# Kernel optimization log

Hardware: AMD Instinct MI355X
Metric: run time of the kernel (lower is better)

## Reference

```python
"""Hybrid YOCO-style decoder trunk: DEPTH//2 chunked causal gMLP (spatial-gating) layers, then DEPTH-DEPTH//2 multi-head latent attention layers that all read one shared K/V.

Shared K/V: the compressed latent, the rotary key, and the per-head keys and values are computed once from the residual stream after the last gMLP layer.
Conditioning: every sub-layer (and the shared K/V path) is modulated by an adaLN shift/scale, and each residual add uses an adaLN gate from c.

Inputs:  x (BATCH, SEQ, D_MODEL) float32, c (BATCH, D_MODEL) float32, plus the weights.
Output:  (BATCH, SEQ, D_MODEL).
"""
import jax, jax.numpy as jnp
from jax import lax

D_MODEL = 2048
BATCH = 4
SEQ = 8192
DEPTH = 4

N_A_LAYERS = DEPTH // 2
N_B_LAYERS = DEPTH - N_A_LAYERS
GM_WIDTH = 2 * D_MODEL
GM_GROUPS = 16
GM_GROUP_DIM = GM_WIDTH // GM_GROUPS
CHUNK = 128
N_HEADS = 16
QK_NOPE_DIM = 128
QK_ROPE_DIM = 64
V_HEAD_DIM = 128
Q_LORA_RANK = 512
KV_LORA_RANK = 512
ATTN_WIDTH = N_HEADS * V_HEAD_DIM
ROPE_THETA = 10000.0
Q_BLOCK = 128
EPS = 1e-6


def rms_norm(x, g):
    xf = x.astype(jnp.float32)
    y = xf * lax.rsqrt(jnp.mean(xf * xf, axis=-1, keepdims=True) + EPS)
    return (y * g.astype(jnp.float32)).astype(x.dtype)


def layer_norm(x, g, b):
    xf = x.astype(jnp.float32)
    mu = jnp.mean(xf, axis=-1, keepdims=True)
    xc = xf - mu
    y = xc * lax.rsqrt(jnp.mean(xc * xc, axis=-1, keepdims=True) + EPS)
    return (y * g.astype(jnp.float32) + b.astype(jnp.float32)).astype(x.dtype)


def ada_mod(c, w, b):
    return (jax.nn.silu(c) @ w + b)[:, None, :]


def rope_tables(seq_len):
    pos = jnp.arange(seq_len, dtype=jnp.float32)
    inv_freq = ROPE_THETA ** (-jnp.arange(0, QK_ROPE_DIM, 2, dtype=jnp.float32) / QK_ROPE_DIM)
    ang = pos[:, None] * inv_freq[None, :]
    return jnp.cos(ang), jnp.sin(ang)


def apply_rope(x, cos, sin):
    xf = x.astype(jnp.float32)
    x1, x2 = jnp.split(xf, 2, axis=-1)
    return jnp.concatenate([x1 * cos - x2 * sin, x2 * cos + x1 * sin], axis=-1).astype(x.dtype)


def gmlp_mixer(h, w_in, ln_g, ln_b, w_s, b_s, w_out):
    B, S, _ = h.shape
    u, v, z = jnp.split(h @ w_in, 3, axis=-1)
    u = jax.nn.gelu(u)
    v = layer_norm(jax.nn.gelu(v), ln_g, ln_b)
    causal = jnp.tril(jnp.ones((CHUNK, CHUNK), dtype=bool))
    ws = jnp.where(causal, w_s, 0.0).astype(v.dtype)
    vc = v.reshape(B, S // CHUNK, CHUNK, GM_GROUPS, GM_GROUP_DIM)
    mixed = jnp.einsum('gts,bnsgc->bntgc', ws, vc) + b_s.T[None, None, :, :, None].astype(v.dtype)
    y = u * mixed.reshape(B, S, GM_WIDTH) * jax.nn.silu(z)
    return y @ w_out


def mla_shared_kv(h, w_dkv, g_kva, w_ukv, g_kn, g_kr, cos, sin):
    B, S, _ = h.shape
    c_kv, k_r = jnp.split(h @ w_dkv, [KV_LORA_RANK], axis=-1)
    c_kv = rms_norm(c_kv, g_kva)
    kv = (c_kv @ w_ukv).reshape(B, S, N_HEADS, QK_NOPE_DIM + V_HEAD_DIM)
    k_nope, v = jnp.split(kv, [QK_NOPE_DIM], axis=-1)
    k_nope = rms_norm(k_nope, g_kn)
    k_rope = apply_rope(rms_norm(k_r, g_kr), cos, sin)
    return k_nope, k_rope, v


def causal_block_attention(q_nope, q_rope, k_nope, k_rope, v):
    B, S, H, _ = q_nope.shape
    nb = S // Q_BLOCK
    scale = (QK_NOPE_DIM + QK_ROPE_DIM) ** -0.5
    qn = q_nope.reshape(B, nb, Q_BLOCK, H, QK_NOPE_DIM).transpose(1, 0, 2, 3, 4)
    qr = q_rope.reshape(B, nb, Q_BLOCK, H, QK_ROPE_DIM).transpose(1, 0, 2, 3, 4)
    k_pos = jnp.arange(S)

    def block(args):
        qn_b, qr_b, i = args
        s = (jnp.einsum('bqhd,bkhd->bhqk', qn_b, k_nope)
             + jnp.einsum('bqhr,bkr->bhqk', qr_b, k_rope)).astype(jnp.float32) * scale
        q_pos = i * Q_BLOCK + jnp.arange(Q_BLOCK)
        s = jnp.where(k_pos[None, :] <= q_pos[:, None], s, -jnp.inf)
        p = jax.nn.softmax(s, axis=-1).astype(v.dtype)
        return jnp.einsum('bhqk,bkhd->bqhd', p, v)

    o = lax.map(block, (qn, qr, jnp.arange(nb)))
    return o.transpose(1, 0, 2, 3, 4).reshape(B, S, H, V_HEAD_DIM)


def mla_mixer(h, k_nope, k_rope, v, w_in, g_qa, w_uq, g_qn, g_qr, w_out, cos, sin):
    B, S, _ = h.shape
    c_q, z = jnp.split(h @ w_in, [Q_LORA_RANK], axis=-1)
    q = (rms_norm(c_q, g_qa) @ w_uq).reshape(B, S, N_HEADS, QK_NOPE_DIM + QK_ROPE_DIM)
    q_nope, q_rope = jnp.split(q, [QK_NOPE_DIM], axis=-1)
    q_nope = rms_norm(q_nope, g_qn)
    q_rope = apply_rope(rms_norm(q_rope, g_qr), cos[:, None, :], sin[:, None, :])
    o = causal_block_attention(q_nope, q_rope, k_nope, k_rope, v)
    y = o.reshape(B, S, ATTN_WIDTH) * jax.nn.silu(z)
    return y @ w_out


def setup_inputs(seed: int = 0) -> dict:
    key = jax.random.key(seed)
    ks = iter(jax.random.split(key, 32))
    D = D_MODEL

    def nrm(shape, std):
        return std * jax.random.normal(next(ks), shape, jnp.float32)

    return {
        "x": nrm((BATCH, SEQ, D), 1.0),
        "c": nrm((BATCH, D), 1.0),
        "ada_w": nrm((DEPTH, D, 3 * D), 0.5 * D ** -0.5),
        "ada_b": nrm((DEPTH, 3 * D), 0.02),
        "norm_g": 1.0 + nrm((DEPTH, D), 0.02),
        "a_w_in": nrm((N_A_LAYERS, D, 3 * GM_WIDTH), D ** -0.5),
        "a_ln_g": 1.0 + nrm((N_A_LAYERS, GM_WIDTH), 0.02),
        "a_ln_b": nrm((N_A_LAYERS, GM_WIDTH), 0.02),
        "a_w_s": nrm((N_A_LAYERS, GM_GROUPS, CHUNK, CHUNK), CHUNK ** -0.5),
        "a_b_s": 1.0 + nrm((N_A_LAYERS, GM_GROUPS, CHUNK), 0.1),
        "a_w_out": nrm((N_A_LAYERS, GM_WIDTH, D), GM_WIDTH ** -0.5),
        "kv_ada_w": nrm((D, 2 * D), 0.5 * D ** -0.5),
        "kv_ada_b": nrm((2 * D,), 0.02),
        "kv_norm_g": 1.0 + nrm((D,), 0.02),
        "kv_w_dkv": nrm((D, KV_LORA_RANK + QK_ROPE_DIM), D ** -0.5),
        "kv_g_kva": 1.0 + nrm((KV_LORA_RANK,), 0.02),
        "kv_w_ukv": nrm((KV_LORA_RANK, N_HEADS * (QK_NOPE_DIM + V_HEAD_DIM)), KV_LORA_RANK ** -0.5),
        "kv_g_kn": 1.0 + nrm((QK_NOPE_DIM,), 0.02),
        "kv_g_kr": 1.0 + nrm((QK_ROPE_DIM,), 0.02),
        "b_w_in": nrm((N_B_LAYERS, D, Q_LORA_RANK + ATTN_WIDTH), D ** -0.5),
        "b_g_qa": 1.0 + nrm((N_B_LAYERS, Q_LORA_RANK), 0.02),
        "b_w_uq": nrm((N_B_LAYERS, Q_LORA_RANK, N_HEADS * (QK_NOPE_DIM + QK_ROPE_DIM)), Q_LORA_RANK ** -0.5),
        "b_g_qn": 1.0 + nrm((N_B_LAYERS, QK_NOPE_DIM), 0.02),
        "b_g_qr": 1.0 + nrm((N_B_LAYERS, QK_ROPE_DIM), 0.02),
        "b_w_out": nrm((N_B_LAYERS, ATTN_WIDTH, D), ATTN_WIDTH ** -0.5),
    }


def reference(x, c, ada_w, ada_b, norm_g, a_w_in, a_ln_g, a_ln_b, a_w_s, a_b_s, a_w_out,
              kv_ada_w, kv_ada_b, kv_norm_g, kv_w_dkv, kv_g_kva, kv_w_ukv, kv_g_kn, kv_g_kr,
              b_w_in, b_g_qa, b_w_uq, b_g_qn, b_g_qr, b_w_out):
    cos, sin = rope_tables(x.shape[1])
    k_nope = k_rope = v = None
    for i in range(DEPTH):
        if i == N_A_LAYERS:
            kv_shift, kv_scale = jnp.split(ada_mod(c, kv_ada_w, kv_ada_b), 2, axis=-1)
            h_kv = rms_norm(x, kv_norm_g) * (1.0 + kv_scale) + kv_shift
            k_nope, k_rope, v = mla_shared_kv(h_kv, kv_w_dkv, kv_g_kva, kv_w_ukv, kv_g_kn, kv_g_kr, cos, sin)
        shift, scale, gate = jnp.split(ada_mod(c, ada_w[i], ada_b[i]), 3, axis=-1)
        h = rms_norm(x, norm_g[i]) * (1.0 + scale) + shift
        if i < N_A_LAYERS:
            out = gmlp_mixer(h, a_w_in[i], a_ln_g[i], a_ln_b[i], a_w_s[i], a_b_s[i], a_w_out[i])
        else:
            j = i - N_A_LAYERS
            out = mla_mixer(h, k_nope, k_rope, v, b_w_in[j], b_g_qa[j], b_w_uq[j], b_g_qn[j],
                            b_g_qr[j], b_w_out[j], cos, sin)
        x = x + gate * out
    return x
```

## Files before the change

### kernel.hip

```cpp
#include <hip/hip_runtime.h>
#include <hip/hip_cooperative_groups.h>
#include <cstdio>
#include <cstdint>
namespace cg = cooperative_groups;

#ifndef PHSEL
#define PHSEL 0xFFFF
#endif
#ifndef MK_SINGLE
#define MK_SINGLE 1
#endif

typedef unsigned short bf16_t;
typedef short bf16x8 __attribute__((ext_vector_type(8)));
typedef float f32x2 __attribute__((ext_vector_type(2)));
typedef float f32x4 __attribute__((ext_vector_type(4)));
typedef float f32x16 __attribute__((ext_vector_type(16)));
typedef unsigned u32x4 __attribute__((ext_vector_type(4)));
typedef unsigned u32x2 __attribute__((ext_vector_type(2)));
#define LAS __attribute__((address_space(3)))

constexpr int T = 32768, DM = 2048, SEQ = 8192, NBATCH = 4;
constexpr int GMW = 4096;
constexpr float EPS = 1e-6f;
constexpr float QSCALE = 0.07216878364870322f * 1.4426950408889634f;

constexpr size_t WS_MOD = 0;
constexpr size_t WS_KVMOD = WS_MOD + 4ull * 4 * 6144 * 4;
constexpr size_t WS_COS = WS_KVMOD + 4ull * 4096 * 4;
constexpr size_t WS_SIN = WS_COS + 8192ull * 32 * 4;
constexpr size_t WS_WINA = WS_SIN + 8192ull * 32 * 4;
constexpr size_t WS_WOUTA = WS_WINA + 2ull * 12288 * 2048 * 2;
constexpr size_t WS_WDKV = WS_WOUTA + 2ull * 2048 * 4096 * 2;
constexpr size_t WS_WKN = WS_WDKV + 768ull * 2048 * 2;
constexpr size_t WS_WV = WS_WKN + 2048ull * 512 * 2;
constexpr size_t WS_WINB = WS_WV + 2048ull * 512 * 2;
constexpr size_t WS_WUQ = WS_WINB + 2ull * 2560 * 2048 * 2;
constexpr size_t WS_WOUTB = WS_WUQ + 2ull * 3072 * 512 * 2;
constexpr size_t WS_ACT = WS_WOUTB + 2ull * 2048 * 2048 * 2;
constexpr size_t WA_H = WS_ACT;
constexpr size_t WA_P = WA_H + (size_t)T * 2048 * 2;
constexpr size_t WA_GV = WA_P + (size_t)T * 4096 * 2;
constexpr size_t WA_STATS = WA_GV + (size_t)T * 4096 * 2;
constexpr size_t WA_END = WA_STATS + (size_t)T * 64 * 2 * 4;
constexpr size_t WB_H = WS_ACT;
constexpr size_t WB_HKV = WB_H + (size_t)T * 2048 * 2;
constexpr size_t WB_Q = WS_ACT;
constexpr size_t WB_CKV = WB_HKV + (size_t)T * 2048 * 2;
constexpr size_t WB_CQ = WB_CKV + (size_t)T * 512 * 2;
constexpr size_t WB_KRAW = WB_CQ + (size_t)T * 512 * 2;
constexpr size_t WB_KROPE = WB_KRAW + (size_t)T * 64 * 4;
constexpr size_t WB_SSQKV = WB_KROPE + (size_t)T * 64 * 2;
constexpr size_t WB_SSQQ = WB_SSQKV + (size_t)T * 8 * 4;
constexpr size_t WB_Z = WB_SSQQ + (size_t)T * 8 * 4;
constexpr size_t WB_KN = WB_Z + (size_t)T * 2048 * 2;
constexpr size_t WB_VT = WB_KN + (size_t)T * 2048 * 2;
constexpr size_t WB_END = WB_VT + (size_t)T * 2048 * 2;
constexpr size_t WS_NEED = WA_END > WB_END ? WA_END : WB_END;
static_assert(WS_NEED <= (1ull << 30), "workspace");

constexpr int LDS_BYTES = 131072;

__device__ __forceinline__ unsigned cvt_pk_bf16(float lo, float hi) { unsigned r; asm volatile("v_cvt_pk_bf16_f32 %0, %1, %2" : "=v"(r) : "v"(lo), "v"(hi)); return r; }
__device__ __forceinline__ float bf2f(unsigned short v) { return __uint_as_float(((unsigned)v) << 16); }
__device__ __forceinline__ float bflo(unsigned w) { return __uint_as_float(w << 16); }
__device__ __forceinline__ float bfhi(unsigned w) { return __uint_as_float(w & 0xffff0000u); }
__device__ __forceinline__ float gelu_f(float x) {
    const float u = x * (1.0f + 0.044715f * x * x);
    const float e = __builtin_amdgcn_exp2f(-2.302208198f * u);
    return x * __builtin_amdgcn_rcpf(1.0f + e);
}
__device__ __forceinline__ float silu_f(float x) { const float e = __builtin_amdgcn_exp2f(-1.4426950408889634f * x); return x * __builtin_amdgcn_rcpf(1.0f + e); }
__device__ __forceinline__ u32x4 pack8f(const float* r) { u32x4 o = {cvt_pk_bf16(r[0], r[1]), cvt_pk_bf16(r[2], r[3]), cvt_pk_bf16(r[4], r[5]), cvt_pk_bf16(r[6], r[7])}; return o; }

template <class Tp> __device__ __forceinline__ Tp* uniform_ptr(Tp* p) { const unsigned long long v = (unsigned long long)p; const unsigned lo = __builtin_amdgcn_readfirstlane((unsigned)v), hi = __builtin_amdgcn_readfirstlane((unsigned)(v >> 32)); return (Tp*)(((unsigned long long)hi << 32) | lo); }
__device__ __forceinline__ float x32_sum(float v) { auto rr = __builtin_amdgcn_permlane32_swap(__float_as_uint(v), __float_as_uint(v), false, false); return __uint_as_float(rr[0]) + __uint_as_float(rr[1]); }
__device__ __forceinline__ float x32_max(float v) { auto rr = __builtin_amdgcn_permlane32_swap(__float_as_uint(v), __float_as_uint(v), false, false); return fmaxf(__uint_as_float(rr[0]), __uint_as_float(rr[1])); }

namespace pg8 {
constexpr int BM = 256, BK = 64, HALF = 128, HTB = HALF * BK * 2, STAGE_BYTES = 8 * HTB, NXCD = 8, WGM = 8;
__host__ __device__ __forceinline__ int lds_byte(int r, int c) { const int st = (r >> 4) * 2 + (c >> 5), rr = r & 15, cc = c & 31, ob = rr * 64 + cc * 2; return st * 1024 + (ob ^ (((ob >> 9) & 1) << 5)); }
__host__ __device__ __forceinline__ void stage_rc(int b, int& R, int& C) { const int st = b / 1024, sb = b % 1024, swz = sb ^ (((sb >> 9) & 1) << 5); R = (st >> 1) * 16 + swz / 64; C = (st & 1) * 32 + (swz % 64) / 2; }
__host__ __device__ __forceinline__ int perm32(int rho) { const int n = rho >> 4, i = rho & 15; return 8 * (i >> 2) + 4 * n + (i & 3); }
struct Unit { int pm, pn; };
struct Gemm { const bf16_t* A; const bf16_t* Bt; int M, N, K; };
struct StaticOrder {
    int nM, nN, nwg, G, c;
    __host__ __device__ void init(int M, int N, int G_, int c_) { nM = M / BM; nN = N / BM; nwg = nM * nN; G = G_; c = c_; }
    __host__ __device__ bool next(int i, Unit& u) const {
        const long L = (long)i * G + c; if (L >= nwg) return false;
        int wgid = (int)L; { const int q = nwg / NXCD, r = nwg % NXCD, xcd = wgid % NXCD, off = wgid / NXCD; wgid = (xcd < r ? xcd * (q + 1) : r * (q + 1) + (xcd - r) * q) + off; }
        const int nig = WGM * nN, gid = wgid / nig, fm = gid * WGM, gsz = (nM - fm) < WGM ? (nM - fm) : WGM;
        u.pm = fm + ((wgid % nig) % gsz); u.pn = (wgid % nig) / gsz; return true;
    }
    __device__ __forceinline__ void a_ready(const Unit&) const {}
    __device__ __forceinline__ void done(const Unit&) const {}
};

template <class Epi, class Sched>
__device__ __forceinline__ void gemm_phase(const int TID, LAS unsigned char* lds, const Gemm g, const Sched& S, const Epi& E) {
    const int tid = TID, wid = __builtin_amdgcn_readfirstlane(tid >> 6), lane = tid & 63, wr = wid >> 2, wc = wid & 3, fr = lane & 15, fq = lane >> 4;
    const int K = g.K, nt = K / BK;
    unsigned voffA[2], voffB[2];
#pragma unroll
    for (int i = 0; i < 2; ++i) { int R, C; stage_rc(tid * 16 + i * 8192, R, C); const int Rb = Epi::PERM ? ((R & ~31) + perm32(R & 31)) : R;
        voffA[i] = (unsigned)(R * K + C) * 2u; voffB[i] = (unsigned)(Rb * K + C) * 2u; }
    const size_t kstep = (size_t)(BK * 2);
    const size_t hstep = (size_t)HALF * K * 2;
    const size_t tstep = 2 * hstep;
    const unsigned ldsw = (unsigned)wid * 1024u;
    const int aoff = lds_byte(wr * 64 + fr, fq * 8), boff = lds_byte(wc * 32 + fr, fq * 8);
#define PG8_SA(b, h) (((b) * 2 + (h)) * HTB)
#define PG8_SB(b, h) ((4 + (b) * 2 + (h)) * HTB)
#define PG8_STAGE(bufoff, gbase, voff) do { _Pragma("unroll") for (int _i = 0; _i < 2; ++_i) \
        __builtin_amdgcn_global_load_lds((const unsigned*)((const char*)(gbase) + (voff)[_i]), (LAS unsigned*)(lds + (bufoff) + ldsw + _i * 8192), 16, 0, 0); } while (0)
#define PG8_LDA(dst, b, h) do { _Pragma("unroll") for (int m = 0; m < 4; ++m) _Pragma("unroll") for (int k = 0; k < 2; ++k) dst[m][k] = *(const LAS bf16x8*)(lds + PG8_SA(b, h) + aoff + m * 2048 + k * 1024); } while (0)
#define PG8_LDB(dst, b, h) do { _Pragma("unroll") for (int n = 0; n < 2; ++n) _Pragma("unroll") for (int k = 0; k < 2; ++k) dst[n][k] = *(const LAS bf16x8*)(lds + PG8_SB(b, h) + boff + n * 2048 + k * 1024); } while (0)
#define PG8_MMA(ai, bj, At, Bt) do { __builtin_amdgcn_s_setprio(1); _Pragma("unroll") for (int m = 0; m < 4; ++m) _Pragma("unroll") for (int n = 0; n < 2; ++n) _Pragma("unroll") for (int k = 0; k < 2; ++k) \
        acc[ai][bj][m][n] = __builtin_amdgcn_mfma_f32_16x16x32_bf16(Bt[n][k], At[m][k], acc[ai][bj][m][n], 0, 0, 0); __builtin_amdgcn_s_setprio(0); } while (0)
#define PG8_WAIT_V(n) asm volatile("s_waitcnt vmcnt(" #n ")" ::: "memory")
#define PG8_WAIT_L(n) asm volatile("s_waitcnt lgkmcnt(" #n ")" ::: "memory")
#define PG8_BAR __builtin_amdgcn_s_barrier()
#define PG8_SCHED __builtin_amdgcn_sched_barrier(0)
    Unit cur, nxt; int ui = 0;
    if (!S.next(0, cur)) return;
    f32x4 acc[2][2][4][2];
#pragma unroll
    for (int a = 0; a < 2; ++a)
#pragma unroll
        for (int b = 0; b < 2; ++b)
#pragma unroll
            for (int m = 0; m < 4; ++m)
#pragma unroll
                for (int n = 0; n < 2; ++n) acc[a][b][m][n] = (f32x4){0.f, 0.f, 0.f, 0.f};
    bf16x8 At[4][2], B0[2][2], B1[2][2];
    const char* cA = (const char*)g.A + (size_t)cur.pm * tstep; const char* cB = (const char*)g.Bt + (size_t)cur.pn * tstep;
    S.a_ready(cur);
    PG8_STAGE(PG8_SB(0, 0), cB, voffB); PG8_STAGE(PG8_SA(0, 0), cA, voffA); PG8_STAGE(PG8_SB(0, 1), cB + hstep, voffB); PG8_STAGE(PG8_SA(0, 1), cA + hstep, voffA);
    if (wr == 1) PG8_BAR;
    PG8_WAIT_V(4); PG8_BAR;
    PG8_STAGE(PG8_SB(1, 0), cB + kstep, voffB); PG8_STAGE(PG8_SA(1, 0), cA + kstep, voffA); PG8_STAGE(PG8_SB(1, 1), cB + hstep + kstep, voffB);
    PG8_WAIT_V(6); PG8_BAR;
    for (;;) {
        const bool has_next = S.next(ui + 1, nxt);
        const char* nA = has_next ? (const char*)g.A + (size_t)nxt.pm * tstep : cA; const char* nB = has_next ? (const char*)g.Bt + (size_t)nxt.pn * tstep : cB;
        for (int t = 0; t < nt; t += 2) {
            const bool last = (t == nt - 2);
            const char* a1 = cA + (size_t)(t + 1) * kstep;
            const char* a2 = last ? nA : cA + (size_t)(t + 2) * kstep; const char* b2 = last ? nB : cB + (size_t)(t + 2) * kstep;
            const char* a3 = a2 + kstep; const char* b3 = b2 + kstep;
            if (last && has_next) S.a_ready(nxt);
            PG8_LDB(B0, 0, 0); PG8_SCHED; PG8_LDA(At, 0, 0); PG8_STAGE(PG8_SA(1, 1), a1 + hstep, voffA);
            PG8_WAIT_L(8); PG8_BAR; PG8_WAIT_L(0); PG8_MMA(0, 0, At, B0); PG8_BAR; PG8_SCHED;
            PG8_LDB(B1, 0, 1); PG8_STAGE(PG8_SB(0, 0), b2, voffB);
            PG8_BAR; PG8_WAIT_L(0); PG8_MMA(0, 1, At, B1); PG8_BAR;
            PG8_LDA(At, 0, 1); PG8_STAGE(PG8_SA(0, 0), a2, voffA);
            PG8_BAR; PG8_WAIT_L(0); PG8_MMA(1, 0, At, B0); PG8_BAR; PG8_SCHED;
            PG8_STAGE(PG8_SB(0, 1), b2 + hstep, voffB);
            PG8_WAIT_V(6); PG8_BAR; PG8_MMA(1, 1, At, B1); PG8_BAR;
            PG8_LDB(B0, 1, 0); PG8_SCHED; PG8_LDA(At, 1, 0); PG8_STAGE(PG8_SA(0, 1), a2 + hstep, voffA);
            PG8_WAIT_L(8); PG8_BAR; PG8_WAIT_L(0); PG8_MMA(0, 0, At, B0); PG8_BAR; PG8_SCHED;
            PG8_LDB(B1, 1, 1); PG8_STAGE(PG8_SB(1, 0), b3, voffB);
            PG8_BAR; PG8_WAIT_L(0); PG8_MMA(0, 1, At, B1); PG8_BAR;
            PG8_LDA(At, 1, 1); PG8_STAGE(PG8_SA(1, 0), a3, voffA);
            PG8_BAR; PG8_WAIT_L(0); PG8_MMA(1, 0, At, B0); PG8_BAR; PG8_SCHED;
            PG8_STAGE(PG8_SB(1, 1), b3 + hstep, voffB);
            PG8_WAIT_V(6); PG8_BAR; PG8_MMA(1, 1, At, B1); PG8_BAR;
        }
        E(acc, cur, wr, wc, fr, fq);
        if (!has_next) break;
#pragma unroll
        for (int a = 0; a < 2; ++a)
#pragma unroll
            for (int b = 0; b < 2; ++b)
#pragma unroll
                for (int m = 0; m < 4; ++m)
#pragma unroll
                    for (int n = 0; n < 2; ++n) acc[a][b][m][n] = (f32x4){0.f, 0.f, 0.f, 0.f};
        cur = nxt; cA = nA; cB = nB; ++ui;
    }
    PG8_WAIT_V(0);
    if (wr == 0) PG8_BAR;
    PG8_BAR;
#undef PG8_SA
#undef PG8_SB
#undef PG8_STAGE
#undef PG8_LDA
#undef PG8_LDB
#undef PG8_MMA
#undef PG8_WAIT_V
#undef PG8_WAIT_L
#undef PG8_BAR
#undef PG8_SCHED
}
}
using pg8::Unit;

struct EpiAin {
    static constexpr bool PERM = true;
    bf16_t* P; bf16_t* GV; float* stats;
    __device__ __forceinline__ void operator()(const f32x4 (&acc)[2][2][4][2], const Unit& u, int wr, int wc, int fr_, int fq_) const {
        int fr = fr_, fq = fq_; asm volatile("" : "+v"(fr), "+v"(fq));
        const int row0 = u.pm * 256 + wr * 64 + fr;
        if (u.pn < 32) {
            const int col = u.pn * 128 + wc * 32 + 8 * fq;
#pragma unroll
            for (int ai = 0; ai < 2; ++ai)
#pragma unroll
                for (int m = 0; m < 4; ++m) {
                    const size_t row = (size_t)(row0 + ai * 128 + m * 16);
                    float r[8];
#pragma unroll
                    for (int n = 0; n < 2; ++n)
#pragma unroll
                        for (int i = 0; i < 4; ++i) r[4 * n + i] = gelu_f(acc[ai][0][m][n][i]) * silu_f(acc[ai][1][m][n][i]);
                    *(u32x4*)(P + row * GMW + col) = pack8f(r);
                }
        } else {
            const int tile = u.pn - 32;
#pragma unroll
            for (int ai = 0; ai < 2; ++ai)
#pragma unroll
                for (int m = 0; m < 4; ++m) {
                    const size_t row = (size_t)(row0 + ai * 128 + m * 16);
                    float s = 0.f, ss = 0.f;
#pragma unroll
                    for (int bj = 0; bj < 2; ++bj) {
                        const int col = tile * 256 + bj * 128 + wc * 32 + 8 * fq;
                        float r[8];
#pragma unroll
                        for (int n = 0; n < 2; ++n)
#pragma unroll
                            for (int i = 0; i < 4; ++i) r[4 * n + i] = gelu_f(acc[ai][bj][m][n][i]);
                        const u32x4 o = pack8f(r);
#pragma unroll
                        for (int q = 0; q < 4; ++q) { const float a = bflo(o[q]), b = bfhi(o[q]); s += a + b; ss += a * a + b * b; }
                        *(u32x4*)(GV + row * GMW + col) = o;
                    }
                    s += __shfl_xor(s, 16); ss += __shfl_xor(ss, 16);
                    s += __shfl_xor(s, 32); ss += __shfl_xor(ss, 32);
                    if (fq == 0) { f32x2 st = {s, ss}; *(f32x2*)(stats + (row * 64 + tile * 4 + wc) * 2) = st; }
                }
        }
    }
};
struct EpiRes {
    static constexpr bool PERM = false;
    const float* xin; float* xout; const float* gate;
    int ldg;
    __device__ __forceinline__ void operator()(const f32x4 (&acc)[2][2][4][2], const Unit& u, int wr, int wc, int fr_, int fq_) const {
        int fr = fr_, fq = fq_; asm volatile("" : "+v"(fr), "+v"(fq));
        const int row0 = u.pm * 256 + wr * 64 + fr, col0 = u.pn * 256 + wc * 32 + 4 * fq;
        const float* gp = gate + (size_t)(u.pm >> 5) * ldg + col0;
        f32x4 gv[2][2];
#pragma unroll
        for (int bj = 0; bj < 2; ++bj)
#pragma unroll
            for (int n = 0; n < 2; ++n) gv[bj][n] = *(const f32x4*)(gp + bj * 128 + n * 16);
#pragma unroll
        for (int ai = 0; ai < 2; ++ai)
#pragma unroll
            for (int m = 0; m < 4; ++m) {
                const size_t off = (size_t)(row0 + ai * 128 + m * 16) * DM + col0;
#pragma unroll
                for (int bj = 0; bj < 2; ++bj)
#pragma unroll
                    for (int n = 0; n < 2; ++n) {
                        const f32x4 xo = *(const f32x4*)(xin + off + bj * 128 + n * 16);
                        *(f32x4*)(xout + off + bj * 128 + n * 16) = xo + gv[bj][n] * acc[ai][bj][m][n];
                    }
            }
    }
};
template <int MODE> struct EpiLat {
    static constexpr bool PERM = true;
    bf16_t* C; float* ssq; float* kr; bf16_t* Z;
    __device__ __forceinline__ void operator()(const f32x4 (&acc)[2][2][4][2], const Unit& u, int wr, int wc, int fr_, int fq_) const {
        int fr = fr_, fq = fq_; asm volatile("" : "+v"(fr), "+v"(fq));
        const int row0 = u.pm * 256 + wr * 64 + fr;
        if (u.pn < 2) {
#pragma unroll
            for (int ai = 0; ai < 2; ++ai)
#pragma unroll
                for (int m = 0; m < 4; ++m) {
                    const size_t row = (size_t)(row0 + ai * 128 + m * 16);
                    float ss = 0.f;
#pragma unroll
                    for (int bj = 0; bj < 2; ++bj) {
                        const int col = u.pn * 256 + bj * 128 + wc * 32 + 8 * fq;
                        float r[8];
#pragma unroll
                        for (int n = 0; n < 2; ++n)
#pragma unroll
                            for (int i = 0; i < 4; ++i) { r[4 * n + i] = acc[ai][bj][m][n][i]; ss += r[4 * n + i] * r[4 * n + i]; }
                        *(u32x4*)(C + row * 512 + col) = pack8f(r);
                    }
                    ss += __shfl_xor(ss, 16); ss += __shfl_xor(ss, 32);
                    if (fq == 0) ssq[row * 8 + u.pn * 4 + wc] = ss;
                }
        } else if (MODE == 0) {
            if (u.pn == 2 && wc < 2) {
#pragma unroll
                for (int ai = 0; ai < 2; ++ai)
#pragma unroll
                    for (int m = 0; m < 4; ++m) {
                        const size_t row = (size_t)(row0 + ai * 128 + m * 16);
                        *(f32x4*)(kr + row * 64 + wc * 32 + 8 * fq) = acc[ai][0][m][0];
                        *(f32x4*)(kr + row * 64 + wc * 32 + 8 * fq + 4) = acc[ai][0][m][1];
                    }
            }
        } else {
#pragma unroll
            for (int ai = 0; ai < 2; ++ai)
#pragma unroll
                for (int m = 0; m < 4; ++m) {
                    const size_t row = (size_t)(row0 + ai * 128 + m * 16);
#pragma unroll
                    for (int bj = 0; bj < 2; ++bj) {
                        const int col = (u.pn - 2) * 256 + bj * 128 + wc * 32 + 8 * fq;
                        float r[8];
#pragma unroll
                        for (int n = 0; n < 2; ++n)
#pragma unroll
                            for (int i = 0; i < 4; ++i) r[4 * n + i] = silu_f(acc[ai][bj][m][n][i]);
                        *(u32x4*)(Z + row * 2048 + col) = pack8f(r);
                    }
                }
        }
    }
};
struct EpiScaled {
    static constexpr bool PERM = true;
    bf16_t* O; int ldc; const float* ssq;
    __device__ __forceinline__ void operator()(const f32x4 (&acc)[2][2][4][2], const Unit& u, int wr, int wc, int fr_, int fq_) const {
        int fr = fr_, fq = fq_; asm volatile("" : "+v"(fr), "+v"(fq));
        const int row0 = u.pm * 256 + wr * 64 + fr;
#pragma unroll
        for (int ai = 0; ai < 2; ++ai)
#pragma unroll
            for (int m = 0; m < 4; ++m) {
                const size_t row = (size_t)(row0 + ai * 128 + m * 16);
                const f32x4 a = *(const f32x4*)(ssq + row * 8), b = *(const f32x4*)(ssq + row * 8 + 4);
                const float rs = rsqrtf((a[0] + a[1] + a[2] + a[3] + b[0] + b[1] + b[2] + b[3]) * (1.0f / 512.0f) + EPS);
#pragma unroll
                for (int bj = 0; bj < 2; ++bj) {
                    const int col = u.pn * 256 + bj * 128 + wc * 32 + 8 * fq;
                    float r[8];
#pragma unroll
                    for (int n = 0; n < 2; ++n)
#pragma unroll
                        for (int i = 0; i < 4; ++i) r[4 * n + i] = acc[ai][bj][m][n][i] * rs;
                    *(u32x4*)(O + row * ldc + col) = pack8f(r);
                }
            }
    }
};
struct EpiVT {
    static constexpr bool PERM = false;
    bf16_t* VT; const float* ssq;
    __device__ __forceinline__ void operator()(const f32x4 (&acc)[2][2][4][2], const Unit& u, int wr, int wc, int fr_, int fq_) const {
        int fr = fr_, fq = fq_; asm volatile("" : "+v"(fr), "+v"(fq));
        const int row0 = u.pm * 256 + wr * 64 + fr;
        const int pg = ((fq & 1) << 1) | (fq >> 1);
#pragma unroll
        for (int bj = 0; bj < 2; ++bj)
#pragma unroll
            for (int n = 0; n < 2; ++n) {
                const int tb = u.pn * 256 + bj * 128 + wc * 32 + 16 * n;
                const int tok0 = tb + 4 * fq;
                f32x4 rs;
#pragma unroll
                for (int i = 0; i < 4; ++i) {
                    const f32x4 a = *(const f32x4*)(ssq + (size_t)(tok0 + i) * 8), b = *(const f32x4*)(ssq + (size_t)(tok0 + i) * 8 + 4);
                    rs[i] = rsqrtf((a[0] + a[1] + a[2] + a[3] + b[0] + b[1] + b[2] + b[3]) * (1.0f / 512.0f) + EPS);
                }
                const int pos0 = tb + 4 * pg;
#pragma unroll
                for (int ai = 0; ai < 2; ++ai)
#pragma unroll
                    for (int m = 0; m < 4; ++m) {
                        const size_t row = (size_t)(row0 + ai * 128 + m * 16);
                        const f32x4 v = acc[ai][bj][m][n] * rs;
                        u32x2 o = {cvt_pk_bf16(v[0], v[1]), cvt_pk_bf16(v[2], v[3])};
                        *(u32x2*)(VT + row * T + pos0) = o;
                    }
            }
    }
};

template <class Epi> __device__ __forceinline__ void run_gemm(const int TID, const int BID, LAS unsigned char* lds, const bf16_t* A, const bf16_t* Bt, int M, int N, int K, const Epi& E) {
    pg8::Gemm g{A, Bt, M, N, K}; pg8::StaticOrder S; S.init(M, N, (int)gridDim.x, (int)BID);
    pg8::gemm_phase<Epi, pg8::StaticOrder>(TID, lds, g, S, E);
}

struct Params {
    const float* in[25];
    float* out;
    unsigned char* ws;
    int ph_lo, ph_hi;
};
enum { I_X = 0, I_C, I_ADA_W, I_ADA_B, I_NORM_G, I_A_W_IN, I_A_LN_G, I_A_LN_B, I_A_W_S, I_A_B_S, I_A_W_OUT, I_KV_ADA_W, I_KV_ADA_B, I_KV_NORM_G, I_KV_W_DKV, I_KV_G_KVA,
       I_KV_W_UKV, I_KV_G_KN, I_KV_G_KR, I_B_W_IN, I_B_G_QA, I_B_W_UQ, I_B_G_QN, I_B_G_QR, I_B_W_OUT };

__device__ __forceinline__ void conv_tile(const int TID, unsigned char* shm, const float* src, int ldsrc, int srccol0, int K, int k0, bf16_t* dst, int n0, const float* scale) {
    float* tile = (float*)shm;
    const int tid = TID;
    {
        const int kk = tid >> 4, c4 = tid & 15;
#pragma unroll
        for (int i = 0; i < 2; ++i) {
            const int k = kk + 32 * i;
            f32x4 v = {0.f, 0.f, 0.f, 0.f};
            if (srccol0 >= 0) v = *(const f32x4*)(src + (size_t)(k0 + k) * ldsrc + srccol0 + 4 * c4);
            float* tp = tile + k * 65 + 4 * c4;
            tp[0] = v[0]; tp[1] = v[1]; tp[2] = v[2]; tp[3] = v[3];
        }
    }
    __syncthreads();
    {
        const int n = tid >> 3, k8 = tid & 7;
        float r[8];
#pragma unroll
        for (int j = 0; j < 8; ++j) { r[j] = tile[(8 * k8 + j) * 65 + n]; if (scale) r[j] *= scale[k0 + 8 * k8 + j]; }
        *(u32x4*)(dst + (size_t)(n0 + n) * K + k0 + 8 * k8) = pack8f(r);
    }
    __syncthreads();
}

__device__ __forceinline__ void phase_prep(const int TID, const int BID, const Params& p, unsigned char* ws, unsigned char* shm) {
    const int tid = TID;
    {
        float* cosT = (float*)(ws + WS_COS); float* sinT = (float*)(ws + WS_SIN);
        for (int idx = BID * 512 + tid; idx < SEQ * 32; idx += gridDim.x * 512) {
            const int pos = idx >> 5, i = idx & 31;
            double f = 1.0; for (int q = 0; q < i; ++q) f *= 0.7498942093324559;
            const float invf = (float)f;
            const float ang = (float)pos * invf;
            const double ad = (double)ang;
            const double n = rint(ad * 0.15915494309189535);
            const double r = ad - n * 6.283185307179586;
            const double r2 = r * r;
            double s = 1.0, c = 1.0;
#pragma unroll 1
            for (int k = 14; k >= 1; --k) { s = 1.0 - s * r2 / (double)((2 * k) * (2 * k + 1)); c = 1.0 - c * r2 / (double)((2 * k - 1) * (2 * k)); }
            cosT[idx] = (float)c; sinT[idx] = (float)(r * s);
        }
    }
    if (BID < 224) {
        float* sc = (float*)shm;
        float* red = (float*)(shm + 32768);
        const float* cin = p.in[I_C];
        for (int i = tid; i < 4 * 2048; i += 512) sc[i] = silu_f(cin[i]);
        __syncthreads();
        const int item = BID;
        const float* W; const float* bias; float* out; int ldw, cb;
        if (item < 192) { const int l = item / 48; cb = item % 48; W = p.in[I_ADA_W] + (size_t)l * 2048 * 6144; ldw = 6144; bias = p.in[I_ADA_B] + l * 6144; out = (float*)(ws + WS_MOD) + (size_t)l * 4 * 6144; }
        else { cb = item - 192; W = p.in[I_KV_ADA_W]; ldw = 4096; bias = p.in[I_KV_ADA_B]; out = (float*)(ws + WS_KVMOD); }
        const int cgp = tid & 31, kg = tid >> 5;
        const float* wp = W + (size_t)(kg * 128) * ldw + cb * 128 + cgp * 4;
        f32x4 a0 = {0.f, 0.f, 0.f, 0.f}, a1 = a0, a2 = a0, a3 = a0;
#pragma unroll 4
        for (int k = 0; k < 128; ++k) {
            const f32x4 w = *(const f32x4*)(wp + (size_t)k * ldw);
            const int kk = kg * 128 + k;
            a0 += w * sc[kk]; a1 += w * sc[2048 + kk]; a2 += w * sc[4096 + kk]; a3 += w * sc[6144 + kk];
        }
        float* rp = red + ((size_t)kg * 128 + cgp * 4) * 4;
#pragma unroll
        for (int e = 0; e < 4; ++e) { rp[e * 4 + 0] = a0[e]; rp[e * 4 + 1] = a1[e]; rp[e * 4 + 2] = a2[e]; rp[e * 4 + 3] = a3[e]; }
        __syncthreads();
        {
            const int col = tid >> 2, b = tid & 3;
            float s = 0.f;
#pragma unroll
            for (int g = 0; g < 16; ++g) s += red[((size_t)g * 128 + col) * 4 + b];
            out[(size_t)b * ldw + cb * 128 + col] = s + bias[cb * 128 + col];
        }
        __syncthreads();
    }
    {
        constexpr int NJ = 13;
        const int ntile[NJ] = {6144, 6144, 2048, 2048, 384, 256, 256, 1280, 1280, 384, 384, 1024, 1024};
        int total = 0;
#pragma unroll
        for (int j = 0; j < NJ; ++j) total += ntile[j];
        for (int tix = BID; tix < total; tix += gridDim.x) {
            int j = 0, rem = tix;
#pragma unroll
            for (int q = 0; q < NJ; ++q) { if (j == q && rem >= ntile[q]) { rem -= ntile[q]; j = q + 1; } }
            const float* src; int ldsrc, K; bf16_t* dst; const float* scale = nullptr; int srccol0, n0, k0;
            if (j < 2) {
                K = 2048; ldsrc = 12288; src = p.in[I_A_W_IN] + (size_t)j * 2048 * 12288; dst = (bf16_t*)(ws + WS_WINA) + (size_t)j * 12288 * 2048;
                const int nt_ = rem / 32; k0 = (rem % 32) * 64; n0 = nt_ * 64;
                const int pn = n0 >> 8, jj = n0 & 255;
                srccol0 = pn < 32 ? (jj < 128 ? 128 * pn + jj : 8192 + 128 * pn + (jj - 128)) : 4096 + 256 * (pn - 32) + jj;
            } else if (j < 4) {
                const int l = j - 2; K = 4096; ldsrc = 2048; src = p.in[I_A_W_OUT] + (size_t)l * 4096 * 2048; dst = (bf16_t*)(ws + WS_WOUTA) + (size_t)l * 2048 * 4096;
                const int nt_ = rem / 64; k0 = (rem % 64) * 64; n0 = nt_ * 64; srccol0 = n0;
            } else if (j == 4) {
                K = 2048; ldsrc = 576; src = p.in[I_KV_W_DKV]; dst = (bf16_t*)(ws + WS_WDKV);
                const int nt_ = rem / 32; k0 = (rem % 32) * 64; n0 = nt_ * 64; srccol0 = n0 < 576 ? n0 : -1;
            } else if (j < 7) {
                K = 512; ldsrc = 4096; src = p.in[I_KV_W_UKV]; dst = (bf16_t*)(ws + (j == 5 ? WS_WKN : WS_WV)); scale = p.in[I_KV_G_KVA];
                const int nt_ = rem / 8; k0 = (rem % 8) * 64; n0 = nt_ * 64;
                srccol0 = (n0 >> 7) * 256 + (j == 6 ? 128 : 0) + (n0 & 127);
            } else if (j < 9) {
                const int l = j - 7; K = 2048; ldsrc = 2560; src = p.in[I_B_W_IN] + (size_t)l * 2048 * 2560; dst = (bf16_t*)(ws + WS_WINB) + (size_t)l * 2560 * 2048;
                const int nt_ = rem / 32; k0 = (rem % 32) * 64; n0 = nt_ * 64; srccol0 = n0;
            } else if (j < 11) {
                const int l = j - 9; K = 512; ldsrc = 3072; src = p.in[I_B_W_UQ] + (size_t)l * 512 * 3072; dst = (bf16_t*)(ws + WS_WUQ) + (size_t)l * 3072 * 512; scale = p.in[I_B_G_QA] + l * 512;
                const int nt_ = rem / 8; k0 = (rem % 8) * 64; n0 = nt_ * 64; srccol0 = n0;
            } else {
                const int l = j - 11; K = 2048; ldsrc = 2048; src = p.in[I_B_W_OUT] + (size_t)l * 2048 * 2048; dst = (bf16_t*)(ws + WS_WOUTB) + (size_t)l * 2048 * 2048;
                const int nt_ = rem / 32; k0 = (rem % 32) * 64; n0 = nt_ * 64; srccol0 = n0;
            }
            conv_tile(TID, shm, src, ldsrc, srccol0, K, k0, dst, n0, scale);
        }
    }
}

__device__ __forceinline__ void phase_norm(const int TID, const int BID, const float* x, const float* g1, const float* sh1, const float* sc1, int ld1, bf16_t* h1,
                           const float* g2, const float* sh2, const float* sc2, int ld2, bf16_t* h2) {
    const int lane = TID & 63, wid = TID >> 6;
    for (int row = BID * 8 + wid; row < T; row += gridDim.x * 8) {
        const int b = row >> 13;
        const f32x4* xr = (const f32x4*)(x + (size_t)row * DM);
        f32x4 v[8]; float ss = 0.f;
#pragma unroll
        for (int i = 0; i < 8; ++i) { v[i] = xr[lane + 64 * i]; ss += v[i][0] * v[i][0] + v[i][1] * v[i][1] + v[i][2] * v[i][2] + v[i][3] * v[i][3]; }
#pragma unroll
        for (int o = 32; o >= 1; o >>= 1) ss += __shfl_xor(ss, o);
        const float rs = rsqrtf(ss * (1.0f / 2048.0f) + EPS);
#pragma unroll
        for (int i = 0; i < 8; ++i) {
            const int k = 4 * (lane + 64 * i);
            const f32x4 gg = *(const f32x4*)(g1 + k), sc = *(const f32x4*)(sc1 + (size_t)b * ld1 + k), sh = *(const f32x4*)(sh1 + (size_t)b * ld1 + k);
            const f32x4 o = (v[i] * rs) * gg * (sc + 1.0f) + sh;
            u32x2 w = {cvt_pk_bf16(o[0], o[1]), cvt_pk_bf16(o[2], o[3])};
            *(u32x2*)(h1 + (size_t)row * DM + k) = w;
        }
        if (h2) {
#pragma unroll
            for (int i = 0; i < 8; ++i) {
                const int k = 4 * (lane + 64 * i);
                const f32x4 gg = *(const f32x4*)(g2 + k), sc = *(const f32x4*)(sc2 + (size_t)b * ld2 + k), sh = *(const f32x4*)(sh2 + (size_t)b * ld2 + k);
                const f32x4 o = (v[i] * rs) * gg * (sc + 1.0f) + sh;
                u32x2 w = {cvt_pk_bf16(o[0], o[1]), cvt_pk_bf16(o[2], o[3])};
                *(u32x2*)(h2 + (size_t)row * DM + k) = w;
            }
        }
    }
}

__device__ __forceinline__ void phase_mix(const int TID, const int BID, unsigned char* shm, bf16_t* P, const bf16_t* GV, const float* stats, const float* w_s, const float* b_s, const float* ln_g, const float* ln_b) {
    constexpr int LD = 136;
    bf16_t* VTl = (bf16_t*)shm;
    bf16_t* WsL = (bf16_t*)(shm + 256 * LD * 2);
    float* st = (float*)(shm + 256 * LD * 2 + 128 * LD * 2);
    const int tid = TID, lane = tid & 63, wid = tid >> 6, l15 = lane & 15, l4 = lane >> 4;
    for (int chunk = BID; chunk < T / 128; chunk += gridDim.x) {
        const int t0 = chunk * 128;
        __syncthreads();
        if (tid < 128) {
            const f32x4* sp = (const f32x4*)(stats + (size_t)(t0 + tid) * 128);
            float s = 0.f, ss = 0.f;
#pragma unroll 8
            for (int i = 0; i < 32; ++i) { const f32x4 v = sp[i]; s += v[0] + v[2]; ss += v[1] + v[3]; }
            const float mean = s * (1.0f / 4096.0f);
            const float var = ss * (1.0f / 4096.0f) - mean * mean;
            st[2 * tid] = mean; st[2 * tid + 1] = rsqrtf(fmaxf(var, 0.f) + EPS);
        }
        __syncthreads();
        for (int g = 0; g < 16; ++g) {
#pragma unroll
            for (int i = 0; i < 8; ++i) {
                const int id = tid + 512 * i, t = id >> 5, s4 = (id & 31) * 4;
                f32x4 w = *(const f32x4*)(w_s + ((size_t)g * 128 + t) * 128 + s4);
#pragma unroll
                for (int e = 0; e < 4; ++e) if (s4 + e > t) w[e] = 0.f;
                u32x2 o = {cvt_pk_bf16(w[0], w[1]), cvt_pk_bf16(w[2], w[3])};
                *(u32x2*)(WsL + t * LD + s4) = o;
            }
#pragma unroll
            for (int i = 0; i < 8; ++i) {
                const int id = tid + 512 * i, s = id >> 5, c8 = (id & 31) * 8;
                const u32x4 raw = *(const u32x4*)(GV + (size_t)(t0 + s) * GMW + g * 256 + c8);
                const float mean = st[2 * s], rstd = st[2 * s + 1];
                const f32x4 g0 = *(const f32x4*)(ln_g + g * 256 + c8), g1 = *(const f32x4*)(ln_g + g * 256 + c8 + 4);
                const f32x4 b0 = *(const f32x4*)(ln_b + g * 256 + c8), b1 = *(const f32x4*)(ln_b + g * 256 + c8 + 4);
                float r[8];
#pragma unroll
                for (int q = 0; q < 4; ++q) { r[2 * q] = bflo(raw[q]); r[2 * q + 1] = bfhi(raw[q]); }
#pragma unroll
                for (int e = 0; e < 8; ++e) {
                    const float gg = e < 4 ? g0[e & 3] : g1[e & 3], bb = e < 4 ? b0[e & 3] : b1[e & 3];
                    const float y = (r[e] - mean) * rstd * gg + bb;
                    const unsigned w = cvt_pk_bf16(y, 0.f);
                    VTl[(c8 + e) * LD + s] = (bf16_t)(w & 0xffffu);
                }
            }
            __syncthreads();
            f32x4 acc[2][8];
#pragma unroll
            for (int cb = 0; cb < 2; ++cb)
#pragma unroll
                for (int tb = 0; tb < 8; ++tb) acc[cb][tb] = (f32x4){0.f, 0.f, 0.f, 0.f};
#pragma unroll
            for (int ks = 0; ks < 4; ++ks) {
                bf16x8 vf[2];
#pragma unroll
                for (int cb = 0; cb < 2; ++cb) vf[cb] = *(const bf16x8*)(VTl + (wid * 32 + cb * 16 + l15) * LD + ks * 32 + l4 * 8);
#pragma unroll
                for (int tb = 0; tb < 8; ++tb) {
                    if (tb >= 2 * ks) {
                        const bf16x8 wf = *(const bf16x8*)(WsL + (tb * 16 + l15) * LD + ks * 32 + l4 * 8);
#pragma unroll
                        for (int cb = 0; cb < 2; ++cb) acc[cb][tb] = __builtin_amdgcn_mfma_f32_16x16x32_bf16(vf[cb], wf, acc[cb][tb], 0, 0, 0);
                    }
                }
            }
#pragma unroll
            for (int tb = 0; tb < 8; ++tb) {
                const int t = tb * 16 + l15;
                const float bs = b_s[g * 128 + t];
#pragma unroll
                for (int cb = 0; cb < 2; ++cb) {
                    bf16_t* pp = P + (size_t)(t0 + t) * GMW + g * 256 + wid * 32 + cb * 16 + l4 * 4;
                    const u32x2 pv = *(const u32x2*)pp;
                    const f32x4 a = acc[cb][tb];
                    u32x2 o = {cvt_pk_bf16(bflo(pv[0]) * (a[0] + bs), bfhi(pv[0]) * (a[1] + bs)), cvt_pk_bf16(bflo(pv[1]) * (a[2] + bs), bfhi(pv[1]) * (a[3] + bs))};
                    *(u32x2*)pp = o;
                }
            }
            __syncthreads();
        }
    }
}

__device__ __forceinline__ void phase_kpost(const int TID, const int BID, bf16_t* KN, const float* KRAW, bf16_t* KROPE, const float* g_kn, const float* g_kr, const float* cosT, const float* sinT) {
    const int lane = TID & 63, wid = TID >> 6;
    const int gw = BID * 8 + wid, nw = gridDim.x * 8;
    {
        const int sub = lane >> 4, l16 = lane & 15;
        const f32x4 ga = *(const f32x4*)(g_kn + l16 * 8), gb = *(const f32x4*)(g_kn + l16 * 8 + 4);
        const size_t nrows = (size_t)T * 16;
        for (size_t r = (size_t)gw * 4 + sub; r < nrows; r += (size_t)nw * 4) {
            u32x4* pp = (u32x4*)(KN + r * 128 + l16 * 8);
            const u32x4 raw = *pp;
            float v[8]; float ss = 0.f;
#pragma unroll
            for (int q = 0; q < 4; ++q) { v[2 * q] = bflo(raw[q]); v[2 * q + 1] = bfhi(raw[q]); ss += v[2 * q] * v[2 * q] + v[2 * q + 1] * v[2 * q + 1]; }
            ss += __shfl_xor(ss, 1); ss += __shfl_xor(ss, 2); ss += __shfl_xor(ss, 4); ss += __shfl_xor(ss, 8);
            const float rs = rsqrtf(ss * (1.0f / 128.0f) + EPS);
#pragma unroll
            for (int e = 0; e < 8; ++e) v[e] = v[e] * rs * (e < 4 ? ga[e & 3] : gb[e & 3]);
            *pp = pack8f(v);
        }
    }
    {
        const float gk = g_kr[lane];
        for (int t = gw; t < T; t += nw) {
            const float x = KRAW[(size_t)t * 64 + lane];
            float ss = x * x;
#pragma unroll
            for (int o = 32; o >= 1; o >>= 1) ss += __shfl_xor(ss, o);
            const float y = x * rsqrtf(ss * (1.0f / 64.0f) + EPS) * gk;
            const float other = __shfl_xor(y, 32);
            const int pos = t & (SEQ - 1), i = lane & 31;
            const float c = cosT[pos * 32 + i], s = sinT[pos * 32 + i];
            const float o = lane < 32 ? (y * c - other * s) : (y * c + other * s);
            KROPE[(size_t)t * 64 + lane] = (bf16_t)(cvt_pk_bf16(o, 0.f) & 0xffffu);
        }
    }
}

__device__ __forceinline__ void phase_attn(const int TID, const int BID, unsigned char* shm, const bf16_t* Q, const bf16_t* KN, const bf16_t* KR, const bf16_t* VT, bf16_t* ZY,
                                           const float* g_qn, const float* g_qr, const float* cosT, const float* sinT) {
    constexpr int KROWB = 400, VROWB = 144, KBYTES = 64 * KROWB, BUFB = KBYTES + 128 * VROWB;
    const int tid = TID, wid = __builtin_amdgcn_readfirstlane(tid >> 6), lane = tid & 63, lq = lane & 31, hi = lane >> 5;
    const int kn_r = tid >> 4, kn_c = tid & 15;
    const int kr_r = tid >> 3, kr_c = tid & 7;
    const int v_r = tid >> 3, v_c = tid & 7;
    const unsigned koff = kn_r * 2048 + kn_c * 8, roff = kr_r * 64 + kr_c * 8, voff = (unsigned)v_r * T + v_c * 8;
    const int kfrag = lq * KROWB + hi * 16;
    const int vfrag = KBYTES + lq * VROWB + hi * 16;
    for (int item = BID; item < 1024; item += gridDim.x) {
        const int bh = item >> 4, pr = item & 15, b = bh >> 4, h = bh & 15;
        const int tokb = b * SEQ;
        for (int half = 0; half < 2; ++half) {
            const int qb = half == 0 ? (31 - pr) : pr;
            const int q0 = qb * 256, nt = 4 * (qb + 1);
            int lqo = lq, hio = hi; asm volatile("" : "+v"(lqo), "+v"(hio));
            const int qrow = q0 + wid * 32 + lq;
            const int qrow_o = q0 + wid * 32 + lqo;
            bf16x8 qf[12];
            {
                const bf16_t* qp = Q + (size_t)(tokb + qrow_o) * 3072 + h * 192 + hio * 8;
#pragma unroll
                for (int ks = 0; ks < 12; ++ks) qf[ks] = *(const bf16x8*)(qp + ks * 16);
                float ssn = 0.f, ssr = 0.f;
#pragma unroll
                for (int ks = 0; ks < 12; ++ks)
#pragma unroll
                    for (int j = 0; j < 8; ++j) { const float v = bf2f((unsigned short)qf[ks][j]); if (ks < 8) ssn += v * v; else ssr += v * v; }
                ssn = x32_sum(ssn); ssr = x32_sum(ssr);
                const float rn = rsqrtf(ssn * (1.0f / 128.0f) + EPS) * QSCALE;
                const float rr = rsqrtf(ssr * (1.0f / 64.0f) + EPS);
#pragma unroll
                for (int ks = 0; ks < 8; ++ks) {
                    const f32x4 ga = *(const f32x4*)(g_qn + ks * 16 + hio * 8), gb = *(const f32x4*)(g_qn + ks * 16 + hio * 8 + 4);
                    float r[8];
#pragma unroll
                    for (int j = 0; j < 8; ++j) r[j] = bf2f((unsigned short)qf[ks][j]) * rn * (j < 4 ? ga[j & 3] : gb[j & 3]);
                    const u32x4 o = pack8f(r);
                    qf[ks] = *(const bf16x8*)&o;
                }
#pragma unroll
                for (int kk = 0; kk < 2; ++kk) {
                    const int i0 = 16 * kk + 8 * hio;
                    float r1[8], r2[8];
#pragma unroll
                    for (int j = 0; j < 8; ++j) {
                        const float x1 = bf2f((unsigned short)qf[8 + kk][j]) * rr * g_qr[i0 + j];
                        const float x2 = bf2f((unsigned short)qf[10 + kk][j]) * rr * g_qr[32 + i0 + j];
                        const float c = cosT[qrow_o * 32 + i0 + j], s = sinT[qrow_o * 32 + i0 + j];
                        r1[j] = (x1 * c - x2 * s) * QSCALE; r2[j] = (x2 * c + x1 * s) * QSCALE;
                    }
                    const u32x4 o1 = pack8f(r1), o2 = pack8f(r2);
                    qf[8 + kk] = *(const bf16x8*)&o1; qf[10 + kk] = *(const bf16x8*)&o2;
                }
            }
            f32x16 O[4];
#pragma unroll
            for (int d = 0; d < 4; ++d)
#pragma unroll
                for (int r = 0; r < 16; ++r) O[d][r] = 0.f;
            float m_run = -1e30f, l_run = 0.f;
            u32x4 st0, st1, st2, st3, st4;
#define ATT_ISSUE_K(t_) do { const size_t tok0 = (size_t)tokb + (size_t)(t_) * 64; \
                const bf16_t* knb = uniform_ptr(KN + tok0 * 2048 + h * 128); const bf16_t* krb = uniform_ptr(KR + tok0 * 64); \
                st0 = *(const u32x4*)(knb + koff); \
                st1 = *(const u32x4*)(knb + koff + 32 * 2048); \
                st2 = *(const u32x4*)(krb + roff); } while (0)
#define ATT_ISSUE_V(t_) do { const size_t tok0 = (size_t)tokb + (size_t)(t_) * 64; \
                const bf16_t* vtb = uniform_ptr(VT + (size_t)(h * 128) * T + tok0); \
                st3 = *(const u32x4*)(vtb + voff); \
                st4 = *(const u32x4*)(vtb + voff + 64 * T); } while (0)
#define ATT_WRITE(buf_) do { unsigned char* bp = shm + (buf_) * BUFB; \
                *(u32x4*)(bp + kn_r * KROWB + kn_c * 16) = st0; \
                *(u32x4*)(bp + (kn_r + 32) * KROWB + kn_c * 16) = st1; \
                *(u32x4*)(bp + kr_r * KROWB + 256 + kr_c * 16) = st2; \
                *(u32x4*)(bp + KBYTES + v_r * VROWB + v_c * 16) = st3; \
                *(u32x4*)(bp + KBYTES + (v_r + 64) * VROWB + v_c * 16) = st4; } while (0)
            __syncthreads();
            ATT_ISSUE_K(0); ATT_ISSUE_V(0);
            ATT_WRITE(0);
            __syncthreads();
            for (int t = 0; t < nt; ++t) {
                const bool has_next = (t + 1 < nt);
                if (has_next) ATT_ISSUE_K(t + 1);
                const int rel = t - (nt - 4);
                const bool active = rel <= (wid >> 1);
                const unsigned char* bp = shm + (t & 1) * BUFB;
                bf16x8 pf[4];
                if (active) {
                    f32x16 S0, S1;
#pragma unroll
                    for (int r = 0; r < 16; ++r) { S0[r] = 0.f; S1[r] = 0.f; }
#define SB_() __builtin_amdgcn_sched_barrier(0)
#define LDK_(dst, ks) do { dst[0] = *(const bf16x8*)(bp + kfrag + (ks) * 32); dst[1] = *(const bf16x8*)(bp + kfrag + 12800 + (ks) * 32); \
                        dst[2] = *(const bf16x8*)(bp + kfrag + ((ks) + 1) * 32); dst[3] = *(const bf16x8*)(bp + kfrag + 12800 + ((ks) + 1) * 32); } while (0)
#define MMK_(s_, ks) do { S0 = __builtin_amdgcn_mfma_f32_32x32x16_bf16(s_[0], qf[ks], S0, 0, 0, 0); S1 = __builtin_amdgcn_mfma_f32_32x32x16_bf16(s_[1], qf[ks], S1, 0, 0, 0); \
                        S0 = __builtin_amdgcn_mfma_f32_32x32x16_bf16(s_[2], qf[(ks) + 1], S0, 0, 0, 0); S1 = __builtin_amdgcn_mfma_f32_32x32x16_bf16(s_[3], qf[(ks) + 1], S1, 0, 0, 0); } while (0)
                    {
                        bf16x8 fa[4], fb[4];
                        LDK_(fa, 0); SB_();
                        LDK_(fb, 2); MMK_(fa, 0); SB_();
                        LDK_(fa, 4); MMK_(fb, 2); SB_();
                        LDK_(fb, 6); MMK_(fa, 4); SB_();
                        LDK_(fa, 8); MMK_(fb, 6); SB_();
                        LDK_(fb, 10); MMK_(fa, 8); SB_();
                        MMK_(fb, 10); SB_();
                    }
                    if (rel >= 0) {
                        const int dq = qrow - t * 64 - 4 * hi;
#pragma unroll
                        for (int r = 0; r < 16; ++r) {
                            const int c = (r & 3) + 8 * (r >> 2);
                            if (c > dq) S0[r] = -__builtin_inff();
                            if (c + 32 > dq) S1[r] = -__builtin_inff();
                        }
                    }
                    float mx = S0[0];
#pragma unroll
                    for (int r = 1; r < 16; ++r) mx = fmaxf(mx, S0[r]);
#pragma unroll
                    for (int r = 0; r < 16; ++r) mx = fmaxf(mx, S1[r]);
                    mx = x32_max(mx);
                    const float mn = fmaxf(m_run, mx);
                    const float alpha = __builtin_amdgcn_exp2f(m_run - mn);
                    m_run = mn;
                    float ps = 0.f;
#pragma unroll
                    for (int r = 0; r < 16; ++r) { S0[r] = __builtin_amdgcn_exp2f(S0[r] - mn); S1[r] = __builtin_amdgcn_exp2f(S1[r] - mn); ps += S0[r] + S1[r]; }
                    l_run = l_run * alpha + ps;
#pragma unroll
                    for (int d = 0; d < 4; ++d)
#pragma unroll
                        for (int r = 0; r < 16; ++r) O[d][r] *= alpha;
                    {
                        u32x4 a = {cvt_pk_bf16(S0[0], S0[1]), cvt_pk_bf16(S0[2], S0[3]), cvt_pk_bf16(S0[4], S0[5]), cvt_pk_bf16(S0[6], S0[7])};
                        u32x4 bq = {cvt_pk_bf16(S0[8], S0[9]), cvt_pk_bf16(S0[10], S0[11]), cvt_pk_bf16(S0[12], S0[13]), cvt_pk_bf16(S0[14], S0[15])};
                        u32x4 c = {cvt_pk_bf16(S1[0], S1[1]), cvt_pk_bf16(S1[2], S1[3]), cvt_pk_bf16(S1[4], S1[5]), cvt_pk_bf16(S1[6], S1[7])};
                        u32x4 d = {cvt_pk_bf16(S1[8], S1[9]), cvt_pk_bf16(S1[10], S1[11]), cvt_pk_bf16(S1[12], S1[13]), cvt_pk_bf16(S1[14], S1[15])};
                        pf[0] = *(const bf16x8*)&a; pf[1] = *(const bf16x8*)&bq; pf[2] = *(const bf16x8*)&c; pf[3] = *(const bf16x8*)&d;
                    }
                }
                if (has_next) ATT_ISSUE_V(t + 1);
                if (active) {
#define LDV_(dst, dp, kp) do { dst[0] = *(const bf16x8*)(bp + vfrag + (2 * (dp)) * 4608 + (2 * (kp)) * 32); dst[1] = *(const bf16x8*)(bp + vfrag + (2 * (dp) + 1) * 4608 + (2 * (kp)) * 32); \
                        dst[2] = *(const bf16x8*)(bp + vfrag + (2 * (dp)) * 4608 + (2 * (kp) + 1) * 32); dst[3] = *(const bf16x8*)(bp + vfrag + (2 * (dp) + 1) * 4608 + (2 * (kp) + 1) * 32); } while (0)
#define MMV_(s_, dp, kp) do { O[2 * (dp)] = __builtin_amdgcn_mfma_f32_32x32x16_bf16(s_[0], pf[2 * (kp)], O[2 * (dp)], 0, 0, 0); O[2 * (dp) + 1] = __builtin_amdgcn_mfma_f32_32x32x16_bf16(s_[1], pf[2 * (kp)], O[2 * (dp) + 1], 0, 0, 0); \
                        O[2 * (dp)] = __builtin_amdgcn_mfma_f32_32x32x16_bf16(s_[2], pf[2 * (kp) + 1], O[2 * (dp)], 0, 0, 0); O[2 * (dp) + 1] = __builtin_amdgcn_mfma_f32_32x32x16_bf16(s_[3], pf[2 * (kp) + 1], O[2 * (dp) + 1], 0, 0, 0); } while (0)
                    {
                        bf16x8 fa[4], fb[4];
                        SB_();
                        LDV_(fa, 0, 0); SB_();
                        LDV_(fb, 0, 1); MMV_(fa, 0, 0); SB_();
                        LDV_(fa, 1, 0); MMV_(fb, 0, 1); SB_();
                        LDV_(fb, 1, 1); MMV_(fa, 1, 0); SB_();
                        MMV_(fb, 1, 1); SB_();
                    }
                }
                if (has_next) ATT_WRITE((t + 1) & 1);
                __syncthreads();
            }
#undef SB_
#undef LDK_
#undef MMK_
#undef LDV_
#undef MMV_
#undef ATT_ISSUE_K
#undef ATT_ISSUE_V
#undef ATT_WRITE
            const float lt = x32_sum(l_run);
            const float inv = 1.0f / lt;
            int lqe = lq, hie = hi; asm volatile("" : "+v"(lqe), "+v"(hie));
            bf16_t* yp = ZY + (size_t)(tokb + q0 + wid * 32 + lqe) * 2048 + h * 128 + 4 * hie;
#pragma unroll
            for (int db = 0; db < 4; ++db)
#pragma unroll
                for (int g4 = 0; g4 < 4; ++g4) {
                    bf16_t* pp = yp + db * 32 + g4 * 8;
                    const u32x2 zv = *(const u32x2*)pp;
                    u32x2 o = {cvt_pk_bf16(O[db][4 * g4 + 0] * inv * bflo(zv[0]), O[db][4 * g4 + 1] * inv * bfhi(zv[0])),
                               cvt_pk_bf16(O[db][4 * g4 + 2] * inv * bflo(zv[1]), O[db][4 * g4 + 3] * inv * bfhi(zv[1]))};
                    *(u32x2*)pp = o;
                }
        }
    }
}

enum { PH_PREP = 0, PH_NORM_A0, PH_AIN0, PH_MIX0, PH_AOUT0, PH_NORM_A1, PH_AIN1, PH_MIX1, PH_AOUT1, PH_NORM_KV, PH_DKV_BIN0, PH_UKV_UQ0, PH_KPOST, PH_ATTN0, PH_BOUT0,
       PH_NORM_B1, PH_BIN1, PH_UQ1, PH_ATTN1, PH_BOUT1, NPH };

__global__ void __launch_bounds__(512, 2) mega(Params p) {
    extern __shared__ __attribute__((aligned(16))) unsigned char shm[];
    LAS unsigned char* lds = (LAS unsigned char*)shm;
    for (int ph = p.ph_lo; ph < p.ph_hi; ++ph) {
        int TID = threadIdx.x, BID = blockIdx.x; unsigned char* ws = p.ws;
        asm volatile("" : "+v"(TID), "+s"(BID), "+s"(ws));
        const float* mod = (const float*)(ws + WS_MOD);
        const float* kvmod = (const float*)(ws + WS_KVMOD);
        const float* cosT = (const float*)(ws + WS_COS);
        const float* sinT = (const float*)(ws + WS_SIN);
        switch (ph) {
#if PHSEL & 1
        case PH_PREP: phase_prep(TID, BID, p, ws, shm); break;
#endif
#if PHSEL & 2
        case PH_NORM_A0: case PH_NORM_A1: case PH_NORM_B1: {
            const int l = ph == PH_NORM_A0 ? 0 : (ph == PH_NORM_A1 ? 1 : 3);
            const float* x = l == 0 ? p.in[I_X] : p.out;
            const float* m = mod + (size_t)l * 4 * 6144;
            phase_norm(TID, BID, x, p.in[I_NORM_G] + l * DM, m, m + 2048, 6144, (bf16_t*)(ws + WA_H), nullptr, nullptr, nullptr, 0, nullptr);
        } break;
#endif
#if PHSEL & 4
        case PH_NORM_KV: {
            const float* m = mod + (size_t)2 * 4 * 6144;
            phase_norm(TID, BID, p.out, p.in[I_NORM_G] + 2 * DM, m, m + 2048, 6144, (bf16_t*)(ws + WB_H), p.in[I_KV_NORM_G], kvmod, kvmod + 2048, 4096, (bf16_t*)(ws + WB_HKV));
        } break;
#endif
#if PHSEL & 8
        case PH_AIN0: case PH_AIN1: {
            const int l = ph == PH_AIN0 ? 0 : 1;
            EpiAin E{(bf16_t*)(ws + WA_P), (bf16_t*)(ws + WA_GV), (float*)(ws + WA_STATS)};
            run_gemm(TID, BID, lds, (const bf16_t*)(ws + WA_H), (const bf16_t*)(ws + WS_WINA) + (size_t)l * 12288 * 2048, T, 12288, 2048, E);
        } break;
#endif
#if PHSEL & 16
        case PH_MIX0: case PH_MIX1: {
            const int l = ph == PH_MIX0 ? 0 : 1;
            phase_mix(TID, BID, shm, (bf16_t*)(ws + WA_P), (const bf16_t*)(ws + WA_GV), (const float*)(ws + WA_STATS), p.in[I_A_W_S] + (size_t)l * 16 * 128 * 128, p.in[I_A_B_S] + l * 16 * 128,
                      p.in[I_A_LN_G] + l * GMW, p.in[I_A_LN_B] + l * GMW);
        } break;
#endif
#if PHSEL & 32
        case PH_AOUT0: case PH_AOUT1: case PH_BOUT0: case PH_BOUT1: {
            const int l = ph == PH_AOUT0 ? 0 : (ph == PH_AOUT1 ? 1 : (ph == PH_BOUT0 ? 2 : 3));
            const float* xin = l == 0 ? p.in[I_X] : p.out;
            EpiRes E{xin, p.out, mod + (size_t)l * 4 * 6144 + 4096, 6144};
            const bf16_t* A = l < 2 ? (const bf16_t*)(ws + WA_P) : (const bf16_t*)(ws + WB_Z);
            const bf16_t* Bt = l < 2 ? (const bf16_t*)(ws + WS_WOUTA) + (size_t)l * 2048 * 4096 : (const bf16_t*)(ws + WS_WOUTB) + (size_t)(l - 2) * 2048 * 2048;
            run_gemm(TID, BID, lds, A, Bt, T, 2048, l < 2 ? 4096 : 2048, E);
        } break;
#endif
#if PHSEL & 64
        case PH_DKV_BIN0: case PH_BIN1: {
            if (ph == PH_DKV_BIN0) {
                EpiLat<0> E{(bf16_t*)(ws + WB_CKV), (float*)(ws + WB_SSQKV), (float*)(ws + WB_KRAW), nullptr};
                run_gemm(TID, BID, lds, (const bf16_t*)(ws + WB_HKV), (const bf16_t*)(ws + WS_WDKV), T, 768, 2048, E);
            }
            const int j = ph == PH_DKV_BIN0 ? 0 : 1;
            EpiLat<1> E{(bf16_t*)(ws + WB_CQ), (float*)(ws + WB_SSQQ), nullptr, (bf16_t*)(ws + WB_Z)};
            run_gemm(TID, BID, lds, (const bf16_t*)(ws + WB_H), (const bf16_t*)(ws + WS_WINB) + (size_t)j * 2560 * 2048, T, 2560, 2048, E);
        } break;
#endif
#if PHSEL & 128
        case PH_UKV_UQ0: case PH_UQ1: {
            if (ph == PH_UKV_UQ0) {
                EpiScaled E{(bf16_t*)(ws + WB_KN), 2048, (const float*)(ws + WB_SSQKV)};
                run_gemm(TID, BID, lds, (const bf16_t*)(ws + WB_CKV), (const bf16_t*)(ws + WS_WKN), T, 2048, 512, E);
                EpiVT E2{(bf16_t*)(ws + WB_VT), (const float*)(ws + WB_SSQKV)};
                run_gemm(TID, BID, lds, (const bf16_t*)(ws + WS_WV), (const bf16_t*)(ws + WB_CKV), 2048, T, 512, E2);
            }
            const int j = ph == PH_UKV_UQ0 ? 0 : 1;
            EpiScaled E{(bf16_t*)(ws + WB_Q), 3072, (const float*)(ws + WB_SSQQ)};
            run_gemm(TID, BID, lds, (const bf16_t*)(ws + WB_CQ), (const bf16_t*)(ws + WS_WUQ) + (size_t)j * 3072 * 512, T, 3072, 512, E);
        } break;
#endif
#if PHSEL & 256
        case PH_KPOST:
            phase_kpost(TID, BID, (bf16_t*)(ws + WB_KN), (const float*)(ws + WB_KRAW), (bf16_t*)(ws + WB_KROPE), p.in[I_KV_G_KN], p.in[I_KV_G_KR], cosT, sinT);
            break;
#endif
#if PHSEL & 512
        case PH_ATTN0: case PH_ATTN1: {
            const int j = ph == PH_ATTN0 ? 0 : 1;
            phase_attn(TID, BID, shm, (const bf16_t*)(ws + WB_Q), (const bf16_t*)(ws + WB_KN), (const bf16_t*)(ws + WB_KROPE), (const bf16_t*)(ws + WB_VT), (bf16_t*)(ws + WB_Z),
                       p.in[I_B_G_QN] + j * 128, p.in[I_B_G_QR] + j * 64, cosT, sinT);
        } break;
#endif
        default: break;
        }
        if (ph + 1 < p.ph_hi) cg::this_grid().sync();
    }
}

extern "C" void kernel_launch(void* const* d_in, const int* in_sizes, int n_in, void* d_out, int out_size, void* d_ws, size_t ws_size, hipStream_t stream) {
    static int grid = 0;
    if (grid == 0) {
        if (n_in != 25 || ws_size < WS_NEED) { fprintf(stderr, "kernel_launch: unexpected n_in %d / ws %zu (need %zu)\n", n_in, ws_size, (size_t)WS_NEED); grid = -1; return; }
        int dev = 0, cus = 0, per_cu = 0;
        hipGetDevice(&dev);
        hipDeviceGetAttribute(&cus, hipDeviceAttributeMultiprocessorCount, dev);
        if (hipFuncSetAttribute((const void*)mega, hipFuncAttributeMaxDynamicSharedMemorySize, LDS_BYTES) != hipSuccess) { fprintf(stderr, "kernel_launch: hipFuncSetAttribute failed\n"); grid = -1; return; }
        if (hipOccupancyMaxActiveBlocksPerMultiprocessor(&per_cu, (const void*)mega, 512, LDS_BYTES) != hipSuccess || per_cu < 1) { fprintf(stderr, "kernel_launch: occupancy query gave %d\n", per_cu); per_cu = 1; }
        (void)hipGetLastError();
        grid = cus * per_cu;
    }
    if (grid < 0) return;
    Params p{};
    for (int i = 0; i < 25; ++i) p.in[i] = (const float*)d_in[i];
    p.out = (float*)d_out; p.ws = (unsigned char*)d_ws;
#if MK_SINGLE
    p.ph_lo = 0; p.ph_hi = NPH;
    void* args[] = {&p};
    hipError_t e = hipLaunchCooperativeKernel((const void*)mega, dim3(grid), dim3(512), args, LDS_BYTES, stream);
    if (e != hipSuccess) fprintf(stderr, "cooperative launch failed: %s (grid %d)\n", hipGetErrorString(e), grid);
#else
    for (int ph = 0; ph < NPH; ++ph) {
        p.ph_lo = ph; p.ph_hi = ph + 1;
        hipLaunchKernelGGL(mega, dim3(grid), dim3(512), LDS_BYTES, stream, p);
    }
#endif
}
```

Measured before the change: 11.26 ms.

## Split gMLP input GEMM, transpose gate path, add custom grid barrier and fast softmax

Result: faster. 10.63 ms (-5.7%).

```diff
diff --git a/kernel.hip b/kernel.hip
--- a/kernel.hip
+++ b/kernel.hip
@@ -6,6 +6,18 @@
 
 #ifndef PHSEL
 #define PHSEL 0xFFFF
+#endif
+#ifndef REP_ATTN
+#define REP_ATTN 1
+#endif
+#ifndef REP_AIN
+#define REP_AIN 1
+#endif
+#ifndef REP_GEMM
+#define REP_GEMM 1
+#endif
+#ifndef REP_LIGHT
+#define REP_LIGHT 1
 #endif
 #ifndef MK_SINGLE
 #define MK_SINGLE 1
@@ -19,13 +31,15 @@
 typedef unsigned u32x4 __attribute__((ext_vector_type(4)));
 typedef unsigned u32x2 __attribute__((ext_vector_type(2)));
 #define LAS __attribute__((address_space(3)))
+#define GAS __attribute__((address_space(1)))
 
 constexpr int T = 32768, DM = 2048, SEQ = 8192, NBATCH = 4;
 constexpr int GMW = 4096;
 constexpr float EPS = 1e-6f;
 constexpr float QSCALE = 0.07216878364870322f * 1.4426950408889634f;
 
-constexpr size_t WS_MOD = 0;
+constexpr size_t WS_BAR = 0;
+constexpr size_t WS_MOD = 4096;
 constexpr size_t WS_KVMOD = WS_MOD + 4ull * 4 * 6144 * 4;
 constexpr size_t WS_COS = WS_KVMOD + 4ull * 4096 * 4;
 constexpr size_t WS_SIN = WS_COS + 8192ull * 32 * 4;
@@ -37,12 +51,13 @@
 constexpr size_t WS_WINB = WS_WV + 2048ull * 512 * 2;
 constexpr size_t WS_WUQ = WS_WINB + 2ull * 2560 * 2048 * 2;
 constexpr size_t WS_WOUTB = WS_WUQ + 2ull * 3072 * 512 * 2;
-constexpr size_t WS_ACT = WS_WOUTB + 2ull * 2048 * 2048 * 2;
+constexpr size_t WS_WS16 = WS_WOUTB + 2ull * 2048 * 2048 * 2;
+constexpr size_t WS_ACT = WS_WS16 + 2ull * 16 * 128 * 128 * 2;
 constexpr size_t WA_H = WS_ACT;
 constexpr size_t WA_P = WA_H + (size_t)T * 2048 * 2;
-constexpr size_t WA_GV = WA_P + (size_t)T * 4096 * 2;
-constexpr size_t WA_STATS = WA_GV + (size_t)T * 4096 * 2;
-constexpr size_t WA_END = WA_STATS + (size_t)T * 64 * 2 * 4;
+constexpr size_t WA_GVT = WA_P + (size_t)T * 4096 * 2;
+constexpr size_t WA_STATS = WA_GVT + (size_t)T * 4096 * 2;
+constexpr size_t WA_END = WA_STATS + (size_t)T * 32 * 2 * 4;
 constexpr size_t WB_H = WS_ACT;
 constexpr size_t WB_HKV = WB_H + (size_t)T * 2048 * 2;
 constexpr size_t WB_Q = WS_ACT;
@@ -56,6 +71,8 @@
 constexpr size_t WB_KN = WB_Z + (size_t)T * 2048 * 2;
 constexpr size_t WB_VT = WB_KN + (size_t)T * 2048 * 2;
 constexpr size_t WB_END = WB_VT + (size_t)T * 2048 * 2;
+constexpr size_t WB_Y = WB_Q + (size_t)T * 3072 * 2;
+static_assert(WB_Y + (size_t)T * 2048 * 2 == WB_KRAW, "Y overlay");
 constexpr size_t WS_NEED = WA_END > WB_END ? WA_END : WB_END;
 static_assert(WS_NEED <= (1ull << 30), "workspace");
 
@@ -73,9 +90,30 @@
 __device__ __forceinline__ float silu_f(float x) { const float e = __builtin_amdgcn_exp2f(-1.4426950408889634f * x); return x * __builtin_amdgcn_rcpf(1.0f + e); }
 __device__ __forceinline__ u32x4 pack8f(const float* r) { u32x4 o = {cvt_pk_bf16(r[0], r[1]), cvt_pk_bf16(r[2], r[3]), cvt_pk_bf16(r[4], r[5]), cvt_pk_bf16(r[6], r[7])}; return o; }
 
-template <class Tp> __device__ __forceinline__ Tp* uniform_ptr(Tp* p) { const unsigned long long v = (unsigned long long)p; const unsigned lo = __builtin_amdgcn_readfirstlane((unsigned)v), hi = __builtin_amdgcn_readfirstlane((unsigned)(v >> 32)); return (Tp*)(((unsigned long long)hi << 32) | lo); }
+template <class Tp> __device__ __forceinline__ Tp* uniform_ptr(Tp* p) {
+    const unsigned long long v = (unsigned long long)p; const unsigned lo = __builtin_amdgcn_readfirstlane((unsigned)v), hi = __builtin_amdgcn_readfirstlane((unsigned)(v >> 32));
+    return (Tp*)(GAS Tp*)(((unsigned long long)hi << 32) | lo);
+}
 __device__ __forceinline__ float x32_sum(float v) { auto rr = __builtin_amdgcn_permlane32_swap(__float_as_uint(v), __float_as_uint(v), false, false); return __uint_as_float(rr[0]) + __uint_as_float(rr[1]); }
 __device__ __forceinline__ float x32_max(float v) { auto rr = __builtin_amdgcn_permlane32_swap(__float_as_uint(v), __float_as_uint(v), false, false); return fmaxf(__uint_as_float(rr[0]), __uint_as_float(rr[1])); }
+
+__device__ __forceinline__ void grid_bar(unsigned* bar, const unsigned epoch, const int TID, const int BID) {
+    __syncthreads();
+    if (TID == 0) {
+        const unsigned G = gridDim.x, g = (unsigned)BID & 7u;
+        const unsigned cnt = (G + 7u - g) >> 3;
+        const unsigned ngrp = G < 8u ? G : 8u;
+        __builtin_amdgcn_fence(__ATOMIC_RELEASE, "agent");
+        const unsigned old = __hip_atomic_fetch_add(bar + 64 * (1 + g), 1u, __ATOMIC_RELAXED, __HIP_MEMORY_SCOPE_AGENT);
+        if (old + 1u == cnt * epoch) {
+            __builtin_amdgcn_fence(__ATOMIC_ACQ_REL, "agent");
+            __hip_atomic_fetch_add(bar, 1u, __ATOMIC_RELAXED, __HIP_MEMORY_SCOPE_AGENT);
+        }
+        while (__hip_atomic_load(bar, __ATOMIC_RELAXED, __HIP_MEMORY_SCOPE_AGENT) < ngrp * epoch) __builtin_amdgcn_s_sleep(1);
+        __builtin_amdgcn_fence(__ATOMIC_ACQUIRE, "agent");
+    }
+    __syncthreads();
+}
 
 namespace pg8 {
 constexpr int BM = 256, BK = 64, HALF = 128, HTB = HALF * BK * 2, STAGE_BYTES = 8 * HTB, NXCD = 8, WGM = 8;
@@ -196,51 +234,79 @@
 }
 using pg8::Unit;
 
-struct EpiAin {
+struct EpiUZ {
     static constexpr bool PERM = true;
-    bf16_t* P; bf16_t* GV; float* stats;
+    bf16_t* P;
     __device__ __forceinline__ void operator()(const f32x4 (&acc)[2][2][4][2], const Unit& u, int wr, int wc, int fr_, int fq_) const {
         int fr = fr_, fq = fq_; asm volatile("" : "+v"(fr), "+v"(fq));
         const int row0 = u.pm * 256 + wr * 64 + fr;
-        if (u.pn < 32) {
-            const int col = u.pn * 128 + wc * 32 + 8 * fq;
-#pragma unroll
-            for (int ai = 0; ai < 2; ++ai)
-#pragma unroll
-                for (int m = 0; m < 4; ++m) {
-                    const size_t row = (size_t)(row0 + ai * 128 + m * 16);
+        const int col = u.pn * 128 + wc * 32 + 8 * fq;
+#pragma unroll
+        for (int ai = 0; ai < 2; ++ai)
+#pragma unroll
+            for (int m = 0; m < 4; ++m) {
+                const size_t row = (size_t)(row0 + ai * 128 + m * 16);
+                float r[8];
+#pragma unroll
+                for (int n = 0; n < 2; ++n)
+#pragma unroll
+                    for (int i = 0; i < 4; ++i) {
+                        const float uu = acc[ai][0][m][n][i], zz = acc[ai][1][m][n][i];
+                        const float eu = __builtin_amdgcn_exp2f(-2.302208198f * (uu * (1.0f + 0.044715f * uu * uu)));
+                        const float ez = __builtin_amdgcn_exp2f(-1.4426950408889634f * zz);
+                        r[4 * n + i] = (uu * zz) * __builtin_amdgcn_rcpf((1.0f + eu) * (1.0f + ez));
+                    }
+                *(u32x4*)(P + row * GMW + col) = pack8f(r);
+            }
+    }
+};
+struct EpiGVT {
+    static constexpr bool PERM = true;
+    bf16_t* GVT; float* stats;
+    __device__ __forceinline__ void operator()(const f32x4 (&acc)[2][2][4][2], const Unit& u, int wr, int wc, int fr_, int fq_) const {
+        int fr = fr_, fq = fq_; asm volatile("" : "+v"(fr), "+v"(fq));
+        const int row0 = u.pm * 256 + wr * 64 + fr;
+        const int tok0 = u.pn * 256 + wc * 32 + 8 * fq;
+        float s[16], ss[16];
+#pragma unroll
+        for (int j = 0; j < 16; ++j) { s[j] = 0.f; ss[j] = 0.f; }
+#pragma unroll
+        for (int ai = 0; ai < 2; ++ai)
+#pragma unroll
+            for (int m = 0; m < 4; ++m) {
+                const size_t row = (size_t)(row0 + ai * 128 + m * 16);
+#pragma unroll
+                for (int bj = 0; bj < 2; ++bj) {
                     float r[8];
 #pragma unroll
                     for (int n = 0; n < 2; ++n)
 #pragma unroll
-                        for (int i = 0; i < 4; ++i) r[4 * n + i] = gelu_f(acc[ai][0][m][n][i]) * silu_f(acc[ai][1][m][n][i]);
-                    *(u32x4*)(P + row * GMW + col) = pack8f(r);
-                }
-        } else {
-            const int tile = u.pn - 32;
-#pragma unroll
-            for (int ai = 0; ai < 2; ++ai)
-#pragma unroll
-                for (int m = 0; m < 4; ++m) {
-                    const size_t row = (size_t)(row0 + ai * 128 + m * 16);
-                    float s = 0.f, ss = 0.f;
-#pragma unroll
-                    for (int bj = 0; bj < 2; ++bj) {
-                        const int col = tile * 256 + bj * 128 + wc * 32 + 8 * fq;
-                        float r[8];
-#pragma unroll
-                        for (int n = 0; n < 2; ++n)
-#pragma unroll
-                            for (int i = 0; i < 4; ++i) r[4 * n + i] = gelu_f(acc[ai][bj][m][n][i]);
-                        const u32x4 o = pack8f(r);
-#pragma unroll
-                        for (int q = 0; q < 4; ++q) { const float a = bflo(o[q]), b = bfhi(o[q]); s += a + b; ss += a * a + b * b; }
-                        *(u32x4*)(GV + row * GMW + col) = o;
-                    }
-                    s += __shfl_xor(s, 16); ss += __shfl_xor(ss, 16);
-                    s += __shfl_xor(s, 32); ss += __shfl_xor(ss, 32);
-                    if (fq == 0) { f32x2 st = {s, ss}; *(f32x2*)(stats + (row * 64 + tile * 4 + wc) * 2) = st; }
-                }
+                        for (int i = 0; i < 4; ++i) r[4 * n + i] = gelu_f(acc[ai][bj][m][n][i]);
+                    const u32x4 o = pack8f(r);
+#pragma unroll
+                    for (int q = 0; q < 4; ++q) { const float a = bflo(o[q]), b = bfhi(o[q]); s[bj * 8 + 2 * q] += a; ss[bj * 8 + 2 * q] += a * a; s[bj * 8 + 2 * q + 1] += b; ss[bj * 8 + 2 * q + 1] += b * b; }
+                    *(u32x4*)(GVT + row * T + tok0 + bj * 128) = o;
+                }
+            }
+#pragma unroll
+        for (int step = 0; step < 4; ++step) {
+            const int msk = 8 >> step, cnt = 8 >> step;
+            const bool up = (fr & msk) != 0;
+#pragma unroll
+            for (int j = 0; j < 8; ++j) {
+                if (j < cnt) {
+                    const float send_s = up ? s[j] : s[j + cnt], keep_s = up ? s[j + cnt] : s[j];
+                    const float send_q = up ? ss[j] : ss[j + cnt], keep_q = up ? ss[j + cnt] : ss[j];
+                    s[j] = keep_s + __shfl_xor(send_s, msk);
+                    ss[j] = keep_q + __shfl_xor(send_q, msk);
+                }
+            }
+        }
+        {
+            const int j = fr;
+            const size_t tok = (size_t)(tok0 + 128 * (j >> 3) + (j & 7));
+            f32x2 st = {s[0], ss[0]};
+            *(f32x2*)(stats + (tok * 32 + u.pm * 2 + wr) * 2) = st;
         }
     }
 };
@@ -407,22 +473,25 @@
     const int tid = TID;
     {
         const int kk = tid >> 4, c4 = tid & 15;
-#pragma unroll
-        for (int i = 0; i < 2; ++i) {
-            const int k = kk + 32 * i;
-            f32x4 v = {0.f, 0.f, 0.f, 0.f};
-            if (srccol0 >= 0) v = *(const f32x4*)(src + (size_t)(k0 + k) * ldsrc + srccol0 + 4 * c4);
-            float* tp = tile + k * 65 + 4 * c4;
-            tp[0] = v[0]; tp[1] = v[1]; tp[2] = v[2]; tp[3] = v[3];
-        }
+        f32x4 v[8];
+#pragma unroll
+        for (int i = 0; i < 8; ++i) {
+            v[i] = (f32x4){0.f, 0.f, 0.f, 0.f};
+            if (srccol0 >= 0) v[i] = *(const f32x4*)(src + (size_t)(k0 + kk + 32 * i) * ldsrc + srccol0 + 4 * c4);
+        }
+#pragma unroll
+        for (int i = 0; i < 8; ++i) { float* tp = tile + (kk + 32 * i) * 65 + 4 * c4; tp[0] = v[i][0]; tp[1] = v[i][1]; tp[2] = v[i][2]; tp[3] = v[i][3]; }
     }
     __syncthreads();
     {
         const int n = tid >> 3, k8 = tid & 7;
-        float r[8];
-#pragma unroll
-        for (int j = 0; j < 8; ++j) { r[j] = tile[(8 * k8 + j) * 65 + n]; if (scale) r[j] *= scale[k0 + 8 * k8 + j]; }
-        *(u32x4*)(dst + (size_t)(n0 + n) * K + k0 + 8 * k8) = pack8f(r);
+#pragma unroll
+        for (int jb = 0; jb < 4; ++jb) {
+            float r[8];
+#pragma unroll
+            for (int j = 0; j < 8; ++j) { r[j] = tile[(64 * jb + 8 * k8 + j) * 65 + n]; if (scale) r[j] *= scale[k0 + 64 * jb + 8 * k8 + j]; }
+            *(u32x4*)(dst + (size_t)(n0 + n) * K + k0 + 64 * jb + 8 * k8) = pack8f(r);
+        }
     }
     __syncthreads();
 }
@@ -459,7 +528,7 @@
         const int cgp = tid & 31, kg = tid >> 5;
         const float* wp = W + (size_t)(kg * 128) * ldw + cb * 128 + cgp * 4;
         f32x4 a0 = {0.f, 0.f, 0.f, 0.f}, a1 = a0, a2 = a0, a3 = a0;
-#pragma unroll 4
+#pragma unroll 8
         for (int k = 0; k < 128; ++k) {
             const f32x4 w = *(const f32x4*)(wp + (size_t)k * ldw);
             const int kk = kg * 128 + k;
@@ -479,8 +548,19 @@
         __syncthreads();
     }
     {
+        const float* wsrc = p.in[I_A_W_S]; bf16_t* wdst = (bf16_t*)(ws + WS_WS16);
+        for (int idx = BID * 512 + TID; idx < 2 * 16 * 128 * 128 / 4; idx += gridDim.x * 512) {
+            const int e = idx * 4, s4 = e & 127, t = (e >> 7) & 127;
+            f32x4 w = *(const f32x4*)(wsrc + e);
+#pragma unroll
+            for (int q = 0; q < 4; ++q) if (s4 + q > t) w[q] = 0.f;
+            u32x2 o = {cvt_pk_bf16(w[0], w[1]), cvt_pk_bf16(w[2], w[3])};
+            *(u32x2*)(wdst + e) = o;
+        }
+    }
+    {
         constexpr int NJ = 13;
-        const int ntile[NJ] = {6144, 6144, 2048, 2048, 384, 256, 256, 1280, 1280, 384, 384, 1024, 1024};
+        const int ntile[NJ] = {1536, 1536, 512, 512, 96, 64, 64, 320, 320, 96, 96, 256, 256};
         int total = 0;
 #pragma unroll
         for (int j = 0; j < NJ; ++j) total += ntile[j];
@@ -491,28 +571,28 @@
             const float* src; int ldsrc, K; bf16_t* dst; const float* scale = nullptr; int srccol0, n0, k0;
             if (j < 2) {
                 K = 2048; ldsrc = 12288; src = p.in[I_A_W_IN] + (size_t)j * 2048 * 12288; dst = (bf16_t*)(ws + WS_WINA) + (size_t)j * 12288 * 2048;
-                const int nt_ = rem / 32; k0 = (rem % 32) * 64; n0 = nt_ * 64;
+                const int nt_ = rem / 8; k0 = (rem % 8) * 256; n0 = nt_ * 64;
                 const int pn = n0 >> 8, jj = n0 & 255;
                 srccol0 = pn < 32 ? (jj < 128 ? 128 * pn + jj : 8192 + 128 * pn + (jj - 128)) : 4096 + 256 * (pn - 32) + jj;
             } else if (j < 4) {
                 const int l = j - 2; K = 4096; ldsrc = 2048; src = p.in[I_A_W_OUT] + (size_t)l * 4096 * 2048; dst = (bf16_t*)(ws + WS_WOUTA) + (size_t)l * 2048 * 4096;
-                const int nt_ = rem / 64; k0 = (rem % 64) * 64; n0 = nt_ * 64; srccol0 = n0;
+                const int nt_ = rem / 16; k0 = (rem % 16) * 256; n0 = nt_ * 64; srccol0 = n0;
             } else if (j == 4) {
                 K = 2048; ldsrc = 576; src = p.in[I_KV_W_DKV]; dst = (bf16_t*)(ws + WS_WDKV);
-                const int nt_ = rem / 32; k0 = (rem % 32) * 64; n0 = nt_ * 64; srccol0 = n0 < 576 ? n0 : -1;
+                const int nt_ = rem / 8; k0 = (rem % 8) * 256; n0 = nt_ * 64; srccol0 = n0 < 576 ? n0 : -1;
             } else if (j < 7) {
                 K = 512; ldsrc = 4096; src = p.in[I_KV_W_UKV]; dst = (bf16_t*)(ws + (j == 5 ? WS_WKN : WS_WV)); scale = p.in[I_KV_G_KVA];
-                const int nt_ = rem / 8; k0 = (rem % 8) * 64; n0 = nt_ * 64;
+                const int nt_ = rem / 2; k0 = (rem % 2) * 256; n0 = nt_ * 64;
                 srccol0 = (n0 >> 7) * 256 + (j == 6 ? 128 : 0) + (n0 & 127);
             } else if (j < 9) {
                 const int l = j - 7; K = 2048; ldsrc = 2560; src = p.in[I_B_W_IN] + (size_t)l * 2048 * 2560; dst = (bf16_t*)(ws + WS_WINB) + (size_t)l * 2560 * 2048;
-                const int nt_ = rem / 32; k0 = (rem % 32) * 64; n0 = nt_ * 64; srccol0 = n0;
+                const int nt_ = rem / 8; k0 = (rem % 8) * 256; n0 = nt_ * 64; srccol0 = n0;
             } else if (j < 11) {
                 const int l = j - 9; K = 512; ldsrc = 3072; src = p.in[I_B_W_UQ] + (size_t)l * 512 * 3072; dst = (bf16_t*)(ws + WS_WUQ) + (size_t)l * 3072 * 512; scale = p.in[I_B_G_QA] + l * 512;
-                const int nt_ = rem / 8; k0 = (rem % 8) * 64; n0 = nt_ * 64; srccol0 = n0;
+                const int nt_ = rem / 2; k0 = (rem % 2) * 256; n0 = nt_ * 64; srccol0 = n0;
             } else {
                 const int l = j - 11; K = 2048; ldsrc = 2048; src = p.in[I_B_W_OUT] + (size_t)l * 2048 * 2048; dst = (bf16_t*)(ws + WS_WOUTB) + (size_t)l * 2048 * 2048;
-                const int nt_ = rem / 32; k0 = (rem % 32) * 64; n0 = nt_ * 64; srccol0 = n0;
+                const int nt_ = rem / 8; k0 = (rem % 8) * 256; n0 = nt_ * 64; srccol0 = n0;
             }
             conv_tile(TID, shm, src, ldsrc, srccol0, K, k0, dst, n0, scale);
         }
@@ -552,7 +632,7 @@
     }
 }
 
-__device__ __forceinline__ void phase_mix(const int TID, const int BID, unsigned char* shm, bf16_t* P, const bf16_t* GV, const float* stats, const float* w_s, const float* b_s, const float* ln_g, const float* ln_b) {
+__device__ __forceinline__ void phase_mix(const int TID, const int BID, unsigned char* shm, bf16_t* P, const bf16_t* GVT, const float* stats, const bf16_t* ws16, const float* b_s, const float* ln_g, const float* ln_b) {
     constexpr int LD = 136;
     bf16_t* VTl = (bf16_t*)shm;
     bf16_t* WsL = (bf16_t*)(shm + 256 * LD * 2);
@@ -562,10 +642,10 @@
         const int t0 = chunk * 128;
         __syncthreads();
         if (tid < 128) {
-            const f32x4* sp = (const f32x4*)(stats + (size_t)(t0 + tid) * 128);
+            const f32x4* sp = (const f32x4*)(stats + (size_t)(t0 + tid) * 64);
             float s = 0.f, ss = 0.f;
-#pragma unroll 8
-            for (int i = 0; i < 32; ++i) { const f32x4 v = sp[i]; s += v[0] + v[2]; ss += v[1] + v[3]; }
+#pragma unroll
+            for (int i = 0; i < 16; ++i) { const f32x4 v = sp[i]; s += v[0] + v[2]; ss += v[1] + v[3]; }
             const float mean = s * (1.0f / 4096.0f);
             const float var = ss * (1.0f / 4096.0f) - mean * mean;
             st[2 * tid] = mean; st[2 * tid + 1] = rsqrtf(fmaxf(var, 0.f) + EPS);
@@ -573,31 +653,25 @@
         __syncthreads();
         for (int g = 0; g < 16; ++g) {
 #pragma unroll
+            for (int i = 0; i < 4; ++i) {
+                const int id = tid + 512 * i, t = id >> 4, s8 = (id & 15) * 8;
+                *(u32x4*)(WsL + t * LD + s8) = *(const u32x4*)(ws16 + ((size_t)g * 128 + t) * 128 + s8);
+            }
+#pragma unroll
             for (int i = 0; i < 8; ++i) {
-                const int id = tid + 512 * i, t = id >> 5, s4 = (id & 31) * 4;
-                f32x4 w = *(const f32x4*)(w_s + ((size_t)g * 128 + t) * 128 + s4);
-#pragma unroll
-                for (int e = 0; e < 4; ++e) if (s4 + e > t) w[e] = 0.f;
-                u32x2 o = {cvt_pk_bf16(w[0], w[1]), cvt_pk_bf16(w[2], w[3])};
-                *(u32x2*)(WsL + t * LD + s4) = o;
-            }
-#pragma unroll
-            for (int i = 0; i < 8; ++i) {
-                const int id = tid + 512 * i, s = id >> 5, c8 = (id & 31) * 8;
-                const u32x4 raw = *(const u32x4*)(GV + (size_t)(t0 + s) * GMW + g * 256 + c8);
-                const float mean = st[2 * s], rstd = st[2 * s + 1];
-                const f32x4 g0 = *(const f32x4*)(ln_g + g * 256 + c8), g1 = *(const f32x4*)(ln_g + g * 256 + c8 + 4);
-                const f32x4 b0 = *(const f32x4*)(ln_b + g * 256 + c8), b1 = *(const f32x4*)(ln_b + g * 256 + c8 + 4);
+                const int id = tid + 512 * i, c = id >> 4, s8 = (id & 15) * 8;
+                const u32x4 raw = *(const u32x4*)(GVT + (size_t)(g * 256 + c) * T + t0 + s8);
+                const float gg = ln_g[g * 256 + c], bb = ln_b[g * 256 + c];
                 float r[8];
 #pragma unroll
                 for (int q = 0; q < 4; ++q) { r[2 * q] = bflo(raw[q]); r[2 * q + 1] = bfhi(raw[q]); }
 #pragma unroll
-                for (int e = 0; e < 8; ++e) {
-                    const float gg = e < 4 ? g0[e & 3] : g1[e & 3], bb = e < 4 ? b0[e & 3] : b1[e & 3];
-                    const float y = (r[e] - mean) * rstd * gg + bb;
-                    const unsigned w = cvt_pk_bf16(y, 0.f);
-                    VTl[(c8 + e) * LD + s] = (bf16_t)(w & 0xffffu);
-                }
+                for (int q = 0; q < 4; ++q) {
+                    const f32x4 mr = *(const f32x4*)(st + 2 * (s8 + 2 * q));
+                    r[2 * q] = (r[2 * q] - mr[0]) * mr[1] * gg + bb;
+                    r[2 * q + 1] = (r[2 * q + 1] - mr[2]) * mr[3] * gg + bb;
+                }
+                *(u32x4*)(VTl + c * LD + s8) = pack8f(r);
             }
             __syncthreads();
             f32x4 acc[2][8];
@@ -674,7 +748,7 @@
     }
 }
 
-__device__ __forceinline__ void phase_attn(const int TID, const int BID, unsigned char* shm, const bf16_t* Q, const bf16_t* KN, const bf16_t* KR, const bf16_t* VT, bf16_t* ZY,
+__device__ __forceinline__ void phase_attn(const int TID, const int BID, unsigned char* shm, const bf16_t* Q, const bf16_t* KN, const bf16_t* KR, const bf16_t* VT, const bf16_t* Zs, bf16_t* Y,
                                            const float* g_qn, const float* g_qr, const float* cosT, const float* sinT) {
     constexpr int KROWB = 400, VROWB = 144, KBYTES = 64 * KROWB, BUFB = KBYTES + 128 * VROWB;
     const int tid = TID, wid = __builtin_amdgcn_readfirstlane(tid >> 6), lane = tid & 63, lq = lane & 31, hi = lane >> 5;
@@ -735,7 +809,7 @@
             for (int d = 0; d < 4; ++d)
 #pragma unroll
                 for (int r = 0; r < 16; ++r) O[d][r] = 0.f;
-            float m_run = -1e30f, l_run = 0.f;
+            float m_run = 0.f, l_run = 0.f; bool mz = true;
             u32x4 st0, st1, st2, st3, st4;
 #define ATT_ISSUE_K(t_) do { const size_t tok0 = (size_t)tokb + (size_t)(t_) * 64; \
                 const bf16_t* knb = uniform_ptr(KN + tok0 * 2048 + h * 128); const bf16_t* krb = uniform_ptr(KR + tok0 * 64); \
@@ -791,23 +865,29 @@
                             if (c + 32 > dq) S1[r] = -__builtin_inff();
                         }
                     }
-                    float mx = S0[0];
-#pragma unroll
-                    for (int r = 1; r < 16; ++r) mx = fmaxf(mx, S0[r]);
-#pragma unroll
-                    for (int r = 0; r < 16; ++r) mx = fmaxf(mx, S1[r]);
+                    float mx = fmaxf(S0[0], S1[0]);
+#pragma unroll
+                    for (int r = 1; r < 16; ++r) mx = fmaxf(mx, fmaxf(S0[r], S1[r]));
                     mx = x32_max(mx);
-                    const float mn = fmaxf(m_run, mx);
-                    const float alpha = __builtin_amdgcn_exp2f(m_run - mn);
-                    m_run = mn;
-                    float ps = 0.f;
-#pragma unroll
-                    for (int r = 0; r < 16; ++r) { S0[r] = __builtin_amdgcn_exp2f(S0[r] - mn); S1[r] = __builtin_amdgcn_exp2f(S1[r] - mn); ps += S0[r] + S1[r]; }
-                    l_run = l_run * alpha + ps;
-#pragma unroll
-                    for (int d = 0; d < 4; ++d)
-#pragma unroll
-                        for (int r = 0; r < 16; ++r) O[d][r] *= alpha;
+                    const bool viol = (mx > 12.0f) || (t == 0 && mx < -64.0f);
+                    const bool fast = mz && (__builtin_amdgcn_ballot_w64(viol) == 0ull);
+                    if (!fast) {
+                        mz = false;
+                        const float mn = (t == 0) ? mx : fmaxf(m_run, mx);
+                        const float alpha = (t == 0) ? 1.0f : __builtin_amdgcn_exp2f(m_run - mn);
+                        m_run = mn;
+                        l_run *= alpha;
+#pragma unroll
+                        for (int r = 0; r < 16; ++r) { S0[r] -= mn; S1[r] -= mn; }
+#pragma unroll
+                        for (int d = 0; d < 4; ++d)
+#pragma unroll
+                            for (int r = 0; r < 16; ++r) O[d][r] *= alpha;
+                    }
+                    float ps = 0.f, ps2 = 0.f;
+#pragma unroll
+                    for (int r = 0; r < 16; ++r) { S0[r] = __builtin_amdgcn_exp2f(S0[r]); S1[r] = __builtin_amdgcn_exp2f(S1[r]); ps += S0[r]; ps2 += S1[r]; }
+                    l_run += ps + ps2;
                     {
                         u32x4 a = {cvt_pk_bf16(S0[0], S0[1]), cvt_pk_bf16(S0[2], S0[3]), cvt_pk_bf16(S0[4], S0[5]), cvt_pk_bf16(S0[6], S0[7])};
                         u32x4 bq = {cvt_pk_bf16(S0[8], S0[9]), cvt_pk_bf16(S0[10], S0[11]), cvt_pk_bf16(S0[12], S0[13]), cvt_pk_bf16(S0[14], S0[15])};
@@ -846,13 +926,14 @@
             const float lt = x32_sum(l_run);
             const float inv = 1.0f / lt;
             int lqe = lq, hie = hi; asm volatile("" : "+v"(lqe), "+v"(hie));
-            bf16_t* yp = ZY + (size_t)(tokb + q0 + wid * 32 + lqe) * 2048 + h * 128 + 4 * hie;
+            const size_t yoff = (size_t)(tokb + q0 + wid * 32 + lqe) * 2048 + h * 128 + 4 * hie;
+            const bf16_t* zp = Zs + yoff; bf16_t* yp = Y + yoff;
 #pragma unroll
             for (int db = 0; db < 4; ++db)
 #pragma unroll
                 for (int g4 = 0; g4 < 4; ++g4) {
                     bf16_t* pp = yp + db * 32 + g4 * 8;
-                    const u32x2 zv = *(const u32x2*)pp;
+                    const u32x2 zv = *(const u32x2*)(zp + db * 32 + g4 * 8);
                     u32x2 o = {cvt_pk_bf16(O[db][4 * g4 + 0] * inv * bflo(zv[0]), O[db][4 * g4 + 1] * inv * bfhi(zv[0])),
                                cvt_pk_bf16(O[db][4 * g4 + 2] * inv * bflo(zv[1]), O[db][4 * g4 + 3] * inv * bfhi(zv[1]))};
                     *(u32x2*)pp = o;
@@ -863,13 +944,37 @@
 
 enum { PH_PREP = 0, PH_NORM_A0, PH_AIN0, PH_MIX0, PH_AOUT0, PH_NORM_A1, PH_AIN1, PH_MIX1, PH_AOUT1, PH_NORM_KV, PH_DKV_BIN0, PH_UKV_UQ0, PH_KPOST, PH_ATTN0, PH_BOUT0,
        PH_NORM_B1, PH_BIN1, PH_UQ1, PH_ATTN1, PH_BOUT1, NPH };
+#if REP_GEMM == 2
+#define RG_(x) x, x,
+#else
+#define RG_(x) x,
+#endif
+#if REP_AIN == 2
+#define RI_(x) x, x,
+#else
+#define RI_(x) x,
+#endif
+#if REP_ATTN == 2
+#define RA_(x) x, x,
+#else
+#define RA_(x) x,
+#endif
+#if REP_LIGHT == 2
+#define RL_(x) x, x,
+#else
+#define RL_(x) x,
+#endif
+__device__ const unsigned char g_seq[] = { RL_(PH_PREP) RL_(PH_NORM_A0) RI_(PH_AIN0) PH_MIX0, RG_(PH_AOUT0) RL_(PH_NORM_A1) RI_(PH_AIN1) PH_MIX1, PH_AOUT1, RL_(PH_NORM_KV) RG_(PH_DKV_BIN0) RG_(PH_UKV_UQ0)
+                                           PH_KPOST, RA_(PH_ATTN0) PH_BOUT0, RL_(PH_NORM_B1) RG_(PH_BIN1) RG_(PH_UQ1) RA_(PH_ATTN1) PH_BOUT1 };
+constexpr int NSEQ = (int)sizeof(g_seq);
 
 __global__ void __launch_bounds__(512, 2) mega(Params p) {
     extern __shared__ __attribute__((aligned(16))) unsigned char shm[];
     LAS unsigned char* lds = (LAS unsigned char*)shm;
-    for (int ph = p.ph_lo; ph < p.ph_hi; ++ph) {
+    for (int pi = p.ph_lo; pi < p.ph_hi; ++pi) {
+        const int ph = g_seq[pi];
         int TID = threadIdx.x, BID = blockIdx.x; unsigned char* ws = p.ws;
-        asm volatile("" : "+v"(TID), "+s"(BID), "+s"(ws));
+        asm volatile("" : "+v"(TID), "+s"(BID));
         const float* mod = (const float*)(ws + WS_MOD);
         const float* kvmod = (const float*)(ws + WS_KVMOD);
         const float* cosT = (const float*)(ws + WS_COS);
@@ -895,14 +1000,17 @@
 #if PHSEL & 8
         case PH_AIN0: case PH_AIN1: {
             const int l = ph == PH_AIN0 ? 0 : 1;
-            EpiAin E{(bf16_t*)(ws + WA_P), (bf16_t*)(ws + WA_GV), (float*)(ws + WA_STATS)};
-            run_gemm(TID, BID, lds, (const bf16_t*)(ws + WA_H), (const bf16_t*)(ws + WS_WINA) + (size_t)l * 12288 * 2048, T, 12288, 2048, E);
+            const bf16_t* W = (const bf16_t*)(ws + WS_WINA) + (size_t)l * 12288 * 2048;
+            EpiUZ E{(bf16_t*)(ws + WA_P)};
+            run_gemm(TID, BID, lds, (const bf16_t*)(ws + WA_H), W, T, 8192, 2048, E);
+            EpiGVT E2{(bf16_t*)(ws + WA_GVT), (float*)(ws + WA_STATS)};
+            run_gemm(TID, BID, lds, W + (size_t)8192 * 2048, (const bf16_t*)(ws + WA_H), 4096, T, 2048, E2);
         } break;
 #endif
 #if PHSEL & 16
         case PH_MIX0: case PH_MIX1: {
             const int l = ph == PH_MIX0 ? 0 : 1;
-            phase_mix(TID, BID, shm, (bf16_t*)(ws + WA_P), (const bf16_t*)(ws + WA_GV), (const float*)(ws + WA_STATS), p.in[I_A_W_S] + (size_t)l * 16 * 128 * 128, p.in[I_A_B_S] + l * 16 * 128,
+            phase_mix(TID, BID, shm, (bf16_t*)(ws + WA_P), (const bf16_t*)(ws + WA_GVT), (const float*)(ws + WA_STATS), (const bf16_t*)(ws + WS_WS16) + (size_t)l * 16 * 128 * 128, p.in[I_A_B_S] + l * 16 * 128,
                       p.in[I_A_LN_G] + l * GMW, p.in[I_A_LN_B] + l * GMW);
         } break;
 #endif
@@ -911,7 +1019,7 @@
             const int l = ph == PH_AOUT0 ? 0 : (ph == PH_AOUT1 ? 1 : (ph == PH_BOUT0 ? 2 : 3));
             const float* xin = l == 0 ? p.in[I_X] : p.out;
             EpiRes E{xin, p.out, mod + (size_t)l * 4 * 6144 + 4096, 6144};
-            const bf16_t* A = l < 2 ? (const bf16_t*)(ws + WA_P) : (const bf16_t*)(ws + WB_Z);
+            const bf16_t* A = l < 2 ? (const bf16_t*)(ws + WA_P) : (const bf16_t*)(ws + WB_Y);
             const bf16_t* Bt = l < 2 ? (const bf16_t*)(ws + WS_WOUTA) + (size_t)l * 2048 * 4096 : (const bf16_t*)(ws + WS_WOUTB) + (size_t)(l - 2) * 2048 * 2048;
             run_gemm(TID, BID, lds, A, Bt, T, 2048, l < 2 ? 4096 : 2048, E);
         } break;
@@ -948,13 +1056,16 @@
 #if PHSEL & 512
         case PH_ATTN0: case PH_ATTN1: {
             const int j = ph == PH_ATTN0 ? 0 : 1;
-            phase_attn(TID, BID, shm, (const bf16_t*)(ws + WB_Q), (const bf16_t*)(ws + WB_KN), (const bf16_t*)(ws + WB_KROPE), (const bf16_t*)(ws + WB_VT), (bf16_t*)(ws + WB_Z),
+            phase_attn(TID, BID, shm, (const bf16_t*)(ws + WB_Q), (const bf16_t*)(ws + WB_KN), (const bf16_t*)(ws + WB_KROPE), (const bf16_t*)(ws + WB_VT), (const bf16_t*)(ws + WB_Z), (bf16_t*)(ws + WB_Y),
                        p.in[I_B_G_QN] + j * 128, p.in[I_B_G_QR] + j * 64, cosT, sinT);
         } break;
 #endif
         default: break;
         }
-        if (ph + 1 < p.ph_hi) cg::this_grid().sync();
+        if (pi + 1 < p.ph_hi) {
+            if (pi == p.ph_lo) cg::this_grid().sync();
+            else grid_bar((unsigned*)(p.ws + WS_BAR), (unsigned)(pi - p.ph_lo), TID, BID);
+        }
     }
 }
 
@@ -975,12 +1086,13 @@
     for (int i = 0; i < 25; ++i) p.in[i] = (const float*)d_in[i];
     p.out = (float*)d_out; p.ws = (unsigned char*)d_ws;
 #if MK_SINGLE
-    p.ph_lo = 0; p.ph_hi = NPH;
+    p.ph_lo = 0; p.ph_hi = NSEQ;
+    if (hipMemsetAsync((char*)d_ws + WS_BAR, 0, 4096, stream) != hipSuccess) { fprintf(stderr, "kernel_launch: memset of the barrier words failed\n"); return; }
     void* args[] = {&p};
     hipError_t e = hipLaunchCooperativeKernel((const void*)mega, dim3(grid), dim3(512), args, LDS_BYTES, stream);
     if (e != hipSuccess) fprintf(stderr, "cooperative launch failed: %s (grid %d)\n", hipGetErrorString(e), grid);
 #else
-    for (int ph = 0; ph < NPH; ++ph) {
+    for (int ph = 0; ph < NSEQ; ++ph) {
         p.ph_lo = ph; p.ph_hi = ph + 1;
         hipLaunchKernelGGL(mega, dim3(grid), dim3(512), LDS_BYTES, stream, p);
     }
```
